# Kernel optimization log

Measured on AMD Instinct MI355X. Metric: run time of the kernel, lower is better.

Reference implementation:

```python
"""Two layers of a hybrid diffusion / flow-matching backbone (parallel head groups), run for
(i) a context pass and (ii) one denoising step, both using the same parameter arrays.

Each layer (post-norm, DeepNorm residual scaling, adaLN modulation):
  mod = SiLU(cond) @ w_ada + b_ada -> shift1, scale1, gate1, shift2, scale2, gate2
  h   = x * (1 + scale1) + shift1
  z   = h @ w_in, columns split into head groups:
        attention   : q (8 heads x 64), k, v (2 kv heads x 64); per-head RMS-norm on q, k;
                      2-D axial rotary on latent tokens only; bidirectional softmax swept in
                      128-query blocks; latent queries see [context keys ; latent keys]
        RG-LRU      : x branch (256) -> centred width-4 depthwise conv -> forward and backward
                      RG-LRU scans (separate gates / decay), summed, times GeLU(gate branch)
        chunk gMLP  : GeLU -> u, v halves (256 each); u * (W_s LN(v) + b), W_s a full 128x128
                      position-mixing matrix per channel group (4 groups), chunks of 128
  x   = LN(alpha * x + gate1 * (concat(groups) @ w_out))
  x   = LN(alpha * x + gate2 * (relu(h2 @ w_ff1 + b_ff1)^2 @ w_ff2 + b_ff2)),  h2 = x*(1+scale2)+shift2
Context tokens use cond = c_ctx and read only context tokens; latent tokens use cond = c and read
cached context keys/values and start each scan direction from that direction's final context state.

Inputs:
  x_prompt  (BATCH, SEQ, D_MODEL)           context tokens of new requests
  x_sample  (DEC_BATCH, DEC_SEQ, D_MODEL)   noisy latent tokens (grid of DEC_SEQ//GRID_W rows x GRID_W)
  c         (DEC_BATCH, D_MODEL)            conditioning vectors of the denoising requests
  cache_k   (DEC_BATCH, DEPTH, PAST_LEN, N_KV_HEADS, HEAD_DIM)  normalised context keys (no rotary)
  cache_v   (DEC_BATCH, DEPTH, PAST_LEN, N_KV_HEADS, HEAD_DIM)  context values
  state_lru (DEC_BATCH, DEPTH, 2, LRU_W)    final context RG-LRU states [forward, backward]
  c_ctx     (D_MODEL,)                      learned context conditioning vector
  followed by per-layer weights stacked on a leading DEPTH axis.
Output tuple:
  (y_prompt       (BATCH, SEQ, D_MODEL),
   y_sample       (DEC_BATCH, DEC_SEQ, D_MODEL),
   new_cache_k    (BATCH, DEPTH, SEQ, N_KV_HEADS, HEAD_DIM),
   new_cache_v    (BATCH, DEPTH, SEQ, N_KV_HEADS, HEAD_DIM),
   new_state_lru  (BATCH, DEPTH, 2, LRU_W))
"""
import jax, jax.numpy as jnp
from jax import lax

D_MODEL = 1024
BATCH = 32
SEQ = 256
DEPTH = 2
DEC_BATCH = 8
DEC_SEQ = 1024
PAST_LEN = 256

GRID_W = 64
Q_BLOCK = 128
CHUNK = 128
HEAD_DIM = 64
ATTN_W = D_MODEL // 2
N_HEADS = ATTN_W // HEAD_DIM
N_KV_HEADS = N_HEADS // 4
KV_W = N_KV_HEADS * HEAD_DIM
LRU_W = D_MODEL // 4
LRU_BLOCKS = 4
LRU_BW = LRU_W // LRU_BLOCKS
CONV_W = 4
RG_C = 8.0
MLP_W = D_MODEL // 4
MLP_GROUPS = 4
MLP_GW = MLP_W // MLP_GROUPS
MIX_W = ATTN_W + LRU_W + MLP_W
IN_W = ATTN_W + 2 * KV_W + 2 * LRU_W + 2 * MLP_W
SPLITS = (ATTN_W, ATTN_W + KV_W, ATTN_W + 2 * KV_W,
          ATTN_W + 2 * KV_W + LRU_W, ATTN_W + 2 * KV_W + 2 * LRU_W)
D_FF = 4 * D_MODEL
ROPE_THETA = 10000.0
ALPHA = (2 * DEPTH) ** 0.25
BETA = (8 * DEPTH) ** -0.25
EPS = 1e-6


def _layernorm(x, g, b):
    xf = x.astype(jnp.float32)
    mu = jnp.mean(xf, -1, keepdims=True)
    var = jnp.mean(jnp.square(xf - mu), -1, keepdims=True)
    return ((xf - mu) * lax.rsqrt(var + EPS) * g + b).astype(x.dtype)


def _rmsnorm(x, g):
    xf = x.astype(jnp.float32)
    return (xf * lax.rsqrt(jnp.mean(xf * xf, -1, keepdims=True) + EPS) * g).astype(x.dtype)


def _axial_rope(x):
    L = x.shape[1]
    rows = L // GRID_W
    pos_row = jnp.repeat(jnp.arange(rows), GRID_W).astype(jnp.float32)
    pos_col = jnp.tile(jnp.arange(GRID_W), rows).astype(jnp.float32)
    n_f = HEAD_DIM // 4
    inv = ROPE_THETA ** (-jnp.arange(n_f, dtype=jnp.float32) / n_f)
    ang = jnp.concatenate([pos_row[:, None] * inv, pos_col[:, None] * inv], -1)
    cos = jnp.cos(ang)[None, :, None, :]
    sin = jnp.sin(ang)[None, :, None, :]
    x1 = x[..., 0::2].astype(jnp.float32)
    x2 = x[..., 1::2].astype(jnp.float32)
    o = jnp.stack([x1 * cos - x2 * sin, x1 * sin + x2 * cos], -1)
    return o.reshape(x.shape).astype(x.dtype)


def _block_attention(q, k, v):
    B, Lq = q.shape[:2]
    G = N_HEADS // N_KV_HEADS
    nb = Lq // Q_BLOCK
    qb = q.reshape(B, nb, Q_BLOCK, N_KV_HEADS, G, HEAD_DIM).transpose(1, 0, 2, 3, 4, 5)
    scale = HEAD_DIM ** -0.5

    def one_block(qblk):
        s = jnp.einsum('bqkgd,btkd->bkgqt', qblk, k).astype(jnp.float32) * scale
        p = jax.nn.softmax(s, axis=-1).astype(v.dtype)
        return jnp.einsum('bkgqt,btkd->bqkgd', p, v)

    o = lax.map(one_block, qb)
    return o.transpose(1, 0, 2, 3, 4, 5).reshape(B, Lq, ATTN_W)


def _dwconv(x, w, b):
    L = x.shape[1]
    left = (CONV_W - 1) // 2
    right = CONV_W - 1 - left
    xp = jnp.pad(x, ((0, 0), (left, right), (0, 0)))
    return sum(xp[:, j:j + L] * w[j] for j in range(CONV_W)) + b


def _rglru_dir(x, wa, ba, wx, bx, lam, h0):
    B, L, _ = x.shape
    xb = x.reshape(B, L, LRU_BLOCKS, LRU_BW)
    r = jax.nn.sigmoid((jnp.einsum('blnc,ncd->blnd', xb, wa).reshape(B, L, LRU_W) + ba).astype(jnp.float32))
    i = jax.nn.sigmoid((jnp.einsum('blnc,ncd->blnd', xb, wx).reshape(B, L, LRU_W) + bx).astype(jnp.float32))
    log_a = -RG_C * jax.nn.softplus(-lam.astype(jnp.float32)) * r
    a = jnp.exp(log_a)
    u = jnp.sqrt(-jnp.expm1(2.0 * log_a)) * i * x.astype(jnp.float32)

    def combine(e1, e2):
        a1, b1 = e1
        a2, b2 = e2
        return a1 * a2, a2 * b1 + b2

    A, Bc = lax.associative_scan(combine, (a, u), axis=1)
    h = A * h0.astype(jnp.float32)[:, None, :] + Bc
    return h, h[:, -1]


def _rglru_bidir(x, lp, h0):
    hf, sf = _rglru_dir(x, lp['wa'][0], lp['ba'][0], lp['wx'][0], lp['bx'][0], lp['lam'][0], h0[:, 0])
    hb, sb = _rglru_dir(jnp.flip(x, 1), lp['wa'][1], lp['ba'][1], lp['wx'][1], lp['bx'][1],
                        lp['lam'][1], h0[:, 1])
    y = (hf + jnp.flip(hb, 1)).astype(x.dtype)
    return y, jnp.stack([sf, sb], 1).astype(x.dtype)


def _chunk_gmlp(zm, lp):
    z = jax.nn.gelu(zm)
    u, v = z[..., :MLP_W], z[..., MLP_W:]
    v = _layernorm(v, lp['mlp_g'], lp['mlp_b'])
    B, L, _ = v.shape
    vb = v.reshape(B, L // CHUNK, CHUNK, MLP_GROUPS, MLP_GW)
    s = jnp.einsum('gpq,bnqgc->bnpgc', lp['ws'], vb) + lp['bs'].T[None, None, :, :, None]
    return u * s.reshape(B, L, MLP_W)


def _mixer(h, lp, ctx):
    B, L, _ = h.shape
    z = h @ lp['w_in']
    q, k, v, xr, gr, zm = jnp.split(z, SPLITS, axis=-1)
    q = _rmsnorm(q.reshape(B, L, N_HEADS, HEAD_DIM), lp['q_g'])
    k = _rmsnorm(k.reshape(B, L, N_KV_HEADS, HEAD_DIM), lp['k_g'])
    v = v.reshape(B, L, N_KV_HEADS, HEAD_DIM)
    if ctx is None:
        attn = _block_attention(q, k, v)
        h0 = jnp.zeros((B, 2, LRU_W), h.dtype)
    else:
        ck, cv, cs = ctx
        keys = jnp.concatenate([ck, _axial_rope(k)], axis=1)
        vals = jnp.concatenate([cv, v], axis=1)
        attn = _block_attention(_axial_rope(q), keys, vals)
        h0 = cs
    xc = _dwconv(xr, lp['conv_w'], lp['conv_b'])
    y_lru, s_fin = _rglru_bidir(xc, lp, h0)
    y_lru = y_lru * jax.nn.gelu(gr)
    y_mlp = _chunk_gmlp(zm, lp)
    out = jnp.concatenate([attn, y_lru, y_mlp], axis=-1) @ lp['w_out']
    return out, k, v, s_fin


def _layer(x, mod, lp, ctx):
    sh1, sc1, g1, sh2, sc2, g2 = jnp.split(mod, 6, axis=-1)
    out, k, v, s = _mixer(x * (1 + sc1) + sh1, lp, ctx)
    x = _layernorm(ALPHA * x + g1 * out, lp['ln1_g'], lp['ln1_b'])
    hff = x * (1 + sc2) + sh2
    f = jnp.square(jax.nn.relu(hff @ lp['w_ff1'] + lp['b_ff1'])) @ lp['w_ff2'] + lp['b_ff2']
    x = _layernorm(ALPHA * x + g2 * f, lp['ln2_g'], lp['ln2_b'])
    return x, k, v, s


def setup_inputs(seed: int = 0) -> dict:
    key = jax.random.key(seed)
    ks = jax.random.split(key, 40)
    nrm = lambda i, shape, s: jax.random.normal(ks[i], shape, jnp.float32) * s
    a8 = jax.random.uniform(ks[20], (DEPTH, 2, LRU_W), jnp.float32, 0.9, 0.999)
    sig = a8 ** (1.0 / RG_C)
    lam = jnp.log(sig) - jnp.log1p(-sig)
    return {
        "x_prompt": nrm(0, (BATCH, SEQ, D_MODEL), 1.0),
        "x_sample": nrm(1, (DEC_BATCH, DEC_SEQ, D_MODEL), 1.0),
        "c": nrm(2, (DEC_BATCH, D_MODEL), 1.0),
        "cache_k": nrm(3, (DEC_BATCH, DEPTH, PAST_LEN, N_KV_HEADS, HEAD_DIM), 1.0),
        "cache_v": nrm(4, (DEC_BATCH, DEPTH, PAST_LEN, N_KV_HEADS, HEAD_DIM), 1.0),
        "state_lru": nrm(5, (DEC_BATCH, DEPTH, 2, LRU_W), 0.5),
        "c_ctx": nrm(6, (D_MODEL,), 1.0),
        "w_ada": nrm(7, (DEPTH, D_MODEL, 6 * D_MODEL), 0.5 * D_MODEL ** -0.5),
        "b_ada": nrm(8, (DEPTH, 6 * D_MODEL), 0.02),
        "w_in": nrm(9, (DEPTH, D_MODEL, IN_W), D_MODEL ** -0.5),
        "q_norm_g": 1.0 + nrm(10, (DEPTH, HEAD_DIM), 0.02),
        "k_norm_g": 1.0 + nrm(11, (DEPTH, HEAD_DIM), 0.02),
        "conv_w": nrm(12, (DEPTH, CONV_W, LRU_W), CONV_W ** -0.5),
        "conv_b": nrm(13, (DEPTH, LRU_W), 0.02),
        "lru_wa": nrm(14, (DEPTH, 2, LRU_BLOCKS, LRU_BW, LRU_BW), LRU_BW ** -0.5),
        "lru_ba": nrm(15, (DEPTH, 2, LRU_W), 0.02),
        "lru_wx": nrm(16, (DEPTH, 2, LRU_BLOCKS, LRU_BW, LRU_BW), LRU_BW ** -0.5),
        "lru_bx": nrm(17, (DEPTH, 2, LRU_W), 0.02),
        "lru_lam": lam,
        "mlp_norm_g": 1.0 + nrm(18, (DEPTH, MLP_W), 0.02),
        "mlp_norm_b": nrm(19, (DEPTH, MLP_W), 0.02),
        "mlp_ws": nrm(21, (DEPTH, MLP_GROUPS, CHUNK, CHUNK), 0.5 * CHUNK ** -0.5),
        "mlp_bs": 1.0 + nrm(22, (DEPTH, MLP_GROUPS, CHUNK), 0.02),
        "w_out": nrm(23, (DEPTH, MIX_W, D_MODEL), BETA * MIX_W ** -0.5),
        "ln1_g": 1.0 + nrm(24, (DEPTH, D_MODEL), 0.02),
        "ln1_b": nrm(25, (DEPTH, D_MODEL), 0.02),
        "w_ff1": nrm(26, (DEPTH, D_MODEL, D_FF), D_MODEL ** -0.5),
        "b_ff1": nrm(27, (DEPTH, D_FF), 0.02),
        "w_ff2": nrm(28, (DEPTH, D_FF, D_MODEL), BETA * D_FF ** -0.5),
        "b_ff2": nrm(29, (DEPTH, D_MODEL), 0.02),
        "ln2_g": 1.0 + nrm(30, (DEPTH, D_MODEL), 0.02),
        "ln2_b": nrm(31, (DEPTH, D_MODEL), 0.02),
    }


def reference(x_prompt, x_sample, c, cache_k, cache_v, state_lru, c_ctx, w_ada, b_ada, w_in,
              q_norm_g, k_norm_g, conv_w, conv_b, lru_wa, lru_ba, lru_wx, lru_bx, lru_lam,
              mlp_norm_g, mlp_norm_b, mlp_ws, mlp_bs, w_out, ln1_g, ln1_b, w_ff1, b_ff1,
              w_ff2, b_ff2, ln2_g, ln2_b):
    y_prompt = x_prompt
    y_sample = x_sample
    new_k, new_v, new_s = [], [], []
    for l in range(DEPTH):
        lp = dict(w_in=w_in[l], q_g=q_norm_g[l], k_g=k_norm_g[l], conv_w=conv_w[l], conv_b=conv_b[l],
                  wa=lru_wa[l], ba=lru_ba[l], wx=lru_wx[l], bx=lru_bx[l], lam=lru_lam[l],
                  mlp_g=mlp_norm_g[l], mlp_b=mlp_norm_b[l], ws=mlp_ws[l], bs=mlp_bs[l],
                  w_out=w_out[l], ln1_g=ln1_g[l], ln1_b=ln1_b[l], w_ff1=w_ff1[l], b_ff1=b_ff1[l],
                  w_ff2=w_ff2[l], b_ff2=b_ff2[l], ln2_g=ln2_g[l], ln2_b=ln2_b[l])
        mod_ctx = (jax.nn.silu(c_ctx) @ w_ada[l] + b_ada[l])[None, None, :]
        mod_lat = (jax.nn.silu(c) @ w_ada[l] + b_ada[l])[:, None, :]
        y_prompt, k_l, v_l, s_l = _layer(y_prompt, mod_ctx, lp, None)
        new_k.append(k_l)
        new_v.append(v_l)
        new_s.append(s_l)
        y_sample, _, _, _ = _layer(y_sample, mod_lat, lp,
                                   (cache_k[:, l], cache_v[:, l], state_lru[:, l]))
    new_cache_k = jnp.stack(new_k, axis=1)
    new_cache_v = jnp.stack(new_v, axis=1)
    new_state_lru = jnp.stack(new_s, axis=1)
    return (y_prompt, y_sample, new_cache_k, new_cache_v, new_state_lru)
```

## Files before the change

### kernel.hip

```cpp
#include <hip/hip_runtime.h>
#include <hip/hip_cooperative_groups.h>
#include <cstdio>
#include <cstdint>
namespace cg = cooperative_groups;

#ifndef MULTI_LAUNCH
#define MULTI_LAUNCH 0
#endif

typedef unsigned short bf16_t;
using bf16x8 = __attribute__((ext_vector_type(8))) short;
using f32x4 = __attribute__((ext_vector_type(4))) float;
#define DEV __device__ __forceinline__
#define VTID ((int)(threadIdx.x & 255))
#define VBID ((int)(blockIdx.x * 2 + (threadIdx.x >> 8)))
#define VNB ((int)(gridDim.x * 2))

constexpr int MT = 16384;
constexpr int NPHASE = 18;
constexpr size_t OFF_YK = 16777216, OFF_YV = OFF_YK + 2097152, OFF_ST = OFF_YV + 2097152;
constexpr float ALPHA = 1.41421356237f;
constexpr float QSCALE = 0.125f * 1.4426950408889634f;
constexpr int SMEM_BYTES = 131072;

struct Params {
  const float *x_prompt, *x_sample, *c, *cache_k, *cache_v, *state_lru, *c_ctx, *w_ada, *b_ada, *w_in,
      *q_g, *k_g, *conv_w, *conv_b, *lru_wa, *lru_ba, *lru_wx, *lru_bx, *lru_lam, *mlp_g, *mlp_b, *mlp_ws, *mlp_bs,
      *w_out, *ln1_g, *ln1_b, *w_ff1, *b_ff1, *w_ff2, *b_ff2, *ln2_g, *ln2_b;
  float* out;
  bf16_t *wt_in, *wt_out, *wt_ff1, *wt_ff2, *wt_lru;
  float *mod, *rope, *cdec;
  bf16_t *abuf;
  bf16_t *zf;
  float *au;
  bf16_t *kb_lat, *vt_lat;
  bf16_t *kb_ctx, *vt_ctx;
  unsigned *bar;
  float *rstat;
};

union U8 { uint4 u; bf16x8 v; bf16_t h[8]; unsigned w[4]; };

DEV float bf2f(bf16_t h) { return __uint_as_float(((unsigned)h) << 16); }
DEV bf16_t f2bf(float f) { unsigned u = __float_as_uint(f); u += 0x7fffu + ((u >> 16) & 1u); return (bf16_t)(u >> 16); }
DEV unsigned pack2(float a, float b) { unsigned r; asm volatile("v_cvt_pk_bf16_f32 %0, %1, %2" : "=v"(r) : "v"(a), "v"(b)); return r; }
DEV float gelu_t(float x) { float y = 0.7978845608028654f * (x + 0.044715f * x * x * x); float t = 1.f - 2.f * __builtin_amdgcn_rcpf(1.f + __expf(2.f * y)); return 0.5f * x * (1.f + t); }
DEV float sigmoidf_(float x) { return __builtin_amdgcn_rcpf(1.f + __expf(-x)); }
DEV int cond_of(int m) { return m < 8192 ? 0 : 1 + ((m - 8192) >> 10); }
DEV f32x4 mfma16(bf16x8 a, bf16x8 b, f32x4 c) { return __builtin_amdgcn_mfma_f32_16x16x32_bf16(a, b, c, 0, 0, 0); }
DEV float wave_sum(float v) {
#pragma unroll
  for (int o = 32; o >= 1; o >>= 1) v += __shfl_xor(v, o);
  return v;
}

DEV void transpose_tile(const float* __restrict__ src, bf16_t* __restrict__ dst, int lds_, int ldd, char* smem) {
  float* T = (float*)smem;
  const int tid = VTID;
#pragma unroll
  for (int i = 0; i < 4; ++i) {
    int k = (tid >> 4) + 16 * i, n4 = (tid & 15) * 4;
    float4 v = *(const float4*)(src + (size_t)k * lds_ + n4);
    T[k * 65 + n4 + 0] = v.x; T[k * 65 + n4 + 1] = v.y; T[k * 65 + n4 + 2] = v.z; T[k * 65 + n4 + 3] = v.w;
  }
  __syncthreads();
#pragma unroll
  for (int i = 0; i < 2; ++i) {
    int n = (tid >> 3) + 32 * i, k8 = (tid & 7) * 8;
    U8 o;
#pragma unroll
    for (int j = 0; j < 4; ++j) o.w[j] = pack2(T[(k8 + 2 * j) * 65 + n], T[(k8 + 2 * j + 1) * 65 + n]);
    *(uint4*)(dst + (size_t)n * ldd + k8) = o.u;
  }
  __syncthreads();
}
DEV void transpose_w(const float* __restrict__ W, bf16_t* __restrict__ Wt, int K, int N, int tk, int tn, char* smem) {
  transpose_tile(W + (size_t)(tk * 64) * N + tn * 64, Wt + (size_t)(tn * 64) * K + tk * 64, N, K, smem);
}

DEV void phase0(const Params& p, char* smem) {
  const int tid = VTID;
  const int NT0 = 192 + 2 * 2768, NITEMS = NT0 + 128 + 64 + 2;
  for (int it = VBID; it < NITEMS; it += VNB) {
    if (it < 192) {
      const int l = it / 96, n0 = (it % 96) * 64;
      float* s = (float*)smem;
      float* red = s + 9 * 1024;
      for (int idx = tid; idx < 9 * 1024; idx += 256) {
        int c = idx >> 10, k = idx & 1023;
        float v = (c == 0) ? p.c_ctx[k] : p.c[(c - 1) * 1024 + k];
        s[idx] = v / (1.f + __expf(-v));
      }
      __syncthreads();
      const int w = tid >> 6, lane = tid & 63, cq = lane & 15, ks = lane >> 4;
      const int kbase = (w * 4 + ks) * 64;
      float acc[9][4];
#pragma unroll
      for (int c = 0; c < 9; ++c) { acc[c][0] = 0.f; acc[c][1] = 0.f; acc[c][2] = 0.f; acc[c][3] = 0.f; }
      const float* wp = p.w_ada + ((size_t)l * 1024 + kbase) * 6144 + n0 + cq * 4;
      for (int kb = 0; kb < 64; kb += 16) {
        float4 wv[16];
#pragma unroll
        for (int j = 0; j < 16; ++j) wv[j] = *(const float4*)(wp + (size_t)(kb + j) * 6144);
#pragma unroll
        for (int j = 0; j < 16; ++j)
#pragma unroll
          for (int c = 0; c < 9; ++c) {
            const float sv = s[c * 1024 + kbase + kb + j];
            acc[c][0] += sv * wv[j].x; acc[c][1] += sv * wv[j].y; acc[c][2] += sv * wv[j].z; acc[c][3] += sv * wv[j].w;
          }
      }
#pragma unroll
      for (int c = 0; c < 9; ++c)
#pragma unroll
        for (int e = 0; e < 4; ++e) {
          float a = acc[c][e];
          a += __shfl_xor(a, 16); a += __shfl_xor(a, 32);
          if (ks == 0) red[(w * 9 + c) * 64 + cq * 4 + e] = a;
        }
      __syncthreads();
      for (int idx = tid; idx < 576; idx += 256) {
        int c = idx >> 6, nn = idx & 63;
        float v = red[(0 * 9 + c) * 64 + nn] + red[(1 * 9 + c) * 64 + nn] + red[(2 * 9 + c) * 64 + nn] + red[(3 * 9 + c) * 64 + nn] +
                  p.b_ada[l * 6144 + n0 + nn];
        p.mod[((size_t)l * 9 + c) * 6144 + n0 + nn] = v;
      }
      __syncthreads();
    } else if (it >= NT0 && it < NT0 + 128) {
      const int j = it - NT0, tt = j & 3, kvh = (j >> 2) & 1, l = (j >> 3) & 1, b = j >> 4;
      transpose_tile(p.cache_v + ((size_t)(b * 2 + l) * 256 + tt * 64) * 128 + kvh * 64, p.vt_lat + ((size_t)((l * 8 + b) * 2 + kvh) * 64) * 1280 + tt * 64, 128, 1280, smem);
    } else if (it >= NT0 + 128 && it < NT0 + 192) {
      const int j = it - NT0 - 128;
#pragma unroll
      for (int i = 0; i < 4; ++i) {
        const int e = (j * 1024 + i * 256 + tid) * 8;
        const int d = e & 63, kvh = (e >> 6) & 1, t = (e >> 7) & 255, l = (e >> 15) & 1, b = e >> 16;
        const float4 a0 = *(const float4*)(p.cache_k + e), a1 = *(const float4*)(p.cache_k + e + 4);
        U8 o; o.w[0] = pack2(a0.x, a0.y); o.w[1] = pack2(a0.z, a0.w); o.w[2] = pack2(a1.x, a1.y); o.w[3] = pack2(a1.z, a1.w);
        *(uint4*)(p.kb_lat + ((size_t)((l * 8 + b) * 2 + kvh) * 1280 + t) * 64 + d) = o.u;
      }
    } else if (it >= NT0 + 192) {
      if (it == NT0 + 192)
      for (int idx = tid; idx < 1024; idx += 256) {
        int pp = idx >> 4, f = idx & 15;
        float inv = powf(10000.f, -(float)f / 16.f);
        float ang = (float)pp * inv;
        float nrev = rintf(ang * 0.15915494309189535f);
        float r = fmaf(-nrev, 6.28125f, ang);
        r = fmaf(-nrev, 0.0019353071795864769f, r);
        p.rope[idx * 2 + 0] = __cosf(r);
        p.rope[idx * 2 + 1] = __sinf(r);
      }
      if (it == NT0 + 192)
      for (int idx = tid; idx < 1024; idx += 256) {
        const float xn = -p.lru_lam[idx];
        p.cdec[idx] = -8.f * (fmaxf(xn, 0.f) + log1pf(expf(-fabsf(xn))));
      }
    } else {
      int t = it - 192;
      const int l = t / 2768, r = t % 2768;
      if (r < 448) transpose_w(p.w_in + (size_t)l * 1024 * 1792, p.wt_in + (size_t)l * 1792 * 1024, 1024, 1792, r / 28, r % 28, smem);
      else if (r < 704) { int i = r - 448; transpose_w(p.w_out + (size_t)l * 1024 * 1024, p.wt_out + (size_t)l * 1024 * 1024, 1024, 1024, i / 16, i % 16, smem); }
      else if (r < 1728) { int i = r - 704; transpose_w(p.w_ff1 + (size_t)l * 1024 * 4096, p.wt_ff1 + (size_t)l * 4096 * 1024, 1024, 4096, i / 64, i % 64, smem); }
      else if (r < 2752) { int i = r - 1728; transpose_w(p.w_ff2 + (size_t)l * 4096 * 1024, p.wt_ff2 + (size_t)l * 1024 * 4096, 4096, 1024, i / 16, i % 16, smem); }
      else {
        int idx = r - 2752;
        int dir = idx >> 3, blk = (idx >> 1) & 3, mat = idx & 1;
        const float* src = (mat == 0 ? p.lru_wa : p.lru_wx) + (size_t)(((l * 2 + dir) * 4 + blk)) * 4096;
        bf16_t* dst = p.wt_lru + (size_t)((((l * 2 + dir) * 4 + blk) * 2 + mat)) * 4096;
        transpose_tile(src, dst, 64, 64, smem);
      }
    }
  }
}

DEV void ln_mod_phase(const Params& p, int l, int mode) {
  const int lane = threadIdx.x & 63, w = threadIdx.x >> 6;
  const float* lg = nullptr; const float* lb = nullptr;
  if (mode == 1) { lg = p.ln2_g + (l - 1) * 1024; lb = p.ln2_b + (l - 1) * 1024; }
  else if (mode == 2) { lg = p.ln1_g + l * 1024; lb = p.ln1_b + l * 1024; }
  else if (mode == 3) { lg = p.ln2_g + l * 1024; lb = p.ln2_b + l * 1024; }
  const int shoff = (mode == 2) ? 3072 : 0;
  const int mstride = gridDim.x * 8;
  float4 nv[4];
  {
    const int m = blockIdx.x * 8 + w;
    const float* src = (mode == 0) ? ((m < 8192) ? p.x_prompt + (size_t)m * 1024 : p.x_sample + (size_t)(m - 8192) * 1024) : p.out + (size_t)m * 1024;
#pragma unroll
    for (int i = 0; i < 4; ++i) nv[i] = *(const float4*)(src + i * 256 + lane * 4);
  }
  for (int m = blockIdx.x * 8 + w; m < MT; m += mstride) {
    float4 v[4];
#pragma unroll
    for (int i = 0; i < 4; ++i) v[i] = nv[i];
    {
      const int mn = (m + mstride < MT) ? m + mstride : m;
      const float* src = (mode == 0) ? ((mn < 8192) ? p.x_prompt + (size_t)mn * 1024 : p.x_sample + (size_t)(mn - 8192) * 1024) : p.out + (size_t)mn * 1024;
#pragma unroll
      for (int i = 0; i < 4; ++i) nv[i] = *(const float4*)(src + i * 256 + lane * 4);
    }
    if (mode != 0) {
      float s = 0.f;
#pragma unroll
      for (int i = 0; i < 4; ++i) s += v[i].x + v[i].y + v[i].z + v[i].w;
      const float mean = wave_sum(s) * (1.f / 1024.f);
      float s2 = 0.f;
#pragma unroll
      for (int i = 0; i < 4; ++i) { float a = v[i].x - mean, b = v[i].y - mean, c = v[i].z - mean, d = v[i].w - mean; s2 += a * a + b * b + c * c + d * d; }
      const float rstd = rsqrtf(wave_sum(s2) * (1.f / 1024.f) + 1e-6f);
#pragma unroll
      for (int i = 0; i < 4; ++i) {
        float4 g = *(const float4*)(lg + i * 256 + lane * 4), b = *(const float4*)(lb + i * 256 + lane * 4);
        v[i].x = (v[i].x - mean) * rstd * g.x + b.x; v[i].y = (v[i].y - mean) * rstd * g.y + b.y;
        v[i].z = (v[i].z - mean) * rstd * g.z + b.z; v[i].w = (v[i].w - mean) * rstd * g.w + b.w;
        if (mode == 3) *(float4*)(p.out + (size_t)m * 1024 + i * 256 + lane * 4) = v[i];
      }
      if (mode != 3 && lane == 0) *(float2*)(p.rstat + (size_t)m * 2) = make_float2(mean, rstd);
    }
    if (mode != 3) {
      const float* md = p.mod + ((size_t)l * 9 + cond_of(m)) * 6144 + shoff;
#pragma unroll
      for (int i = 0; i < 4; ++i) {
        float4 sh = *(const float4*)(md + i * 256 + lane * 4), sc = *(const float4*)(md + 1024 + i * 256 + lane * 4);
        uint2 o;
        o.x = pack2(v[i].x * (1.f + sc.x) + sh.x, v[i].y * (1.f + sc.y) + sh.y);
        o.y = pack2(v[i].z * (1.f + sc.z) + sh.z, v[i].w * (1.f + sc.w) + sh.w);
        *(uint2*)(p.abuf + (size_t)m * 1024 + i * 256 + lane * 4) = o;
      }
    }
  }
}

#define LAS3 __attribute__((address_space(3)))
namespace g8 {
constexpr int BM = 256, BK = 64, HALF = 128, HTB = HALF * BK * 2, NXCD = 8, WGM = 8;
DEV int lds_byte(int r, int c) { const int st = (r >> 4) * 2 + (c >> 5), rr = r & 15, cc = c & 31, ob = rr * 64 + cc * 2; return st * 1024 + (ob ^ (((ob >> 9) & 1) << 5)); }
DEV void stage_rc(int b, int& R, int& C) { const int st = b / 1024, sb = b % 1024, swz = sb ^ (((sb >> 9) & 1) << 5); R = (st >> 1) * 16 + swz / 64; C = (st & 1) * 32 + (swz % 64) / 2; }
DEV bool unit_of(int i, int nM, int nN, int& pm, int& pn) {
  const int nwg = nM * nN;
  const long L = (long)i * gridDim.x + blockIdx.x; if (L >= nwg) return false;
  int wgid = (int)L; { const int q = nwg / NXCD, r = nwg % NXCD, xcd = wgid % NXCD, off = wgid / NXCD; wgid = (xcd < r ? xcd * (q + 1) : r * (q + 1) + (xcd - r) * q) + off; }
  const int nig = WGM * nN, gid = wgid / nig, fm = gid * WGM, gsz = (nM - fm) < WGM ? (nM - fm) : WGM;
  pm = fm + ((wgid % nig) % gsz); pn = (wgid % nig) / gsz; return true;
}
}

template <int EPI>
DEV void gemm_epilogue(const Params& p, int l, f32x4 (&acc)[2][2][4][2], int pm, int pn, int wr, int wc, int fr, int fq) {
  const int brow = pm * 256, bcol = pn * 256;
  const float* md = p.mod + ((size_t)l * 9 + cond_of(brow)) * 6144;
#pragma unroll
  for (int bj = 0; bj < 2; ++bj)
#pragma unroll
    for (int n = 0; n < 2; ++n) {
      const int col = bcol + bj * 128 + wc * 32 + n * 16 + fq * 4;
      float4 gate = make_float4(0.f, 0.f, 0.f, 0.f), bias = make_float4(0.f, 0.f, 0.f, 0.f);
      if (EPI == 2) gate = *(const float4*)(md + 2048 + col);
      if (EPI == 3) bias = *(const float4*)(p.b_ff1 + l * 4096 + col);
      if (EPI == 4) { gate = *(const float4*)(md + 5120 + col); bias = *(const float4*)(p.b_ff2 + l * 1024 + col); }
#pragma unroll
      for (int ai = 0; ai < 2; ++ai)
#pragma unroll
        for (int m = 0; m < 4; ++m) {
          const int row = brow + ai * 128 + wr * 64 + m * 16 + fr;
          const f32x4 v = acc[ai][bj][m][n];
          if (EPI == 1) {
            uint2 o; o.x = pack2(v[0], v[1]); o.y = pack2(v[2], v[3]);
            *(uint2*)(p.zf + (size_t)row * 1792 + col) = o;
          } else if (EPI == 2) {
            const float* xs = (l == 0) ? ((row < 8192) ? p.x_prompt + (size_t)row * 1024 : p.x_sample + (size_t)(row - 8192) * 1024) : p.out + (size_t)row * 1024;
            const float4 x = *(const float4*)(xs + col);
            *(float4*)(p.out + (size_t)row * 1024 + col) = make_float4(ALPHA * x.x + gate.x * v[0], ALPHA * x.y + gate.y * v[1], ALPHA * x.z + gate.z * v[2], ALPHA * x.w + gate.w * v[3]);
          } else if (EPI == 3) {
            const float t0 = fmaxf(v[0] + bias.x, 0.f), t1 = fmaxf(v[1] + bias.y, 0.f), t2 = fmaxf(v[2] + bias.z, 0.f), t3 = fmaxf(v[3] + bias.w, 0.f);
            uint2 o; o.x = pack2(t0 * t0, t1 * t1); o.y = pack2(t2 * t2, t3 * t3);
            *(uint2*)(p.zf + (size_t)row * 4096 + col) = o;
          } else {
            float* xo = p.out + (size_t)row * 1024 + col;
            const float4 x = *(const float4*)xo;
            *(float4*)xo = make_float4(ALPHA * x.x + gate.x * (v[0] + bias.x), ALPHA * x.y + gate.y * (v[1] + bias.y), ALPHA * x.z + gate.z * (v[2] + bias.z), ALPHA * x.w + gate.w * (v[3] + bias.w));
          }
        }
    }
}

template <int EPI>
DEV void gemm_epilogue_lnres(const Params& p, int l, f32x4 (&acc)[2][2][4][2], int pm, int pn, int wr, int wc, int fr, int fq) {
  const int brow = pm * 256, bcol = pn * 256;
  const float* md = p.mod + ((size_t)l * 9 + cond_of(brow)) * 6144;
  float mean[2][4], rstd[2][4];
  {
    const unsigned so = (unsigned)(brow + wr * 64 + fr) * 2u;
#pragma unroll
    for (int ai = 0; ai < 2; ++ai)
#pragma unroll
      for (int m = 0; m < 4; ++m) { const float2 t = *(const float2*)(p.rstat + (so + (unsigned)((ai * 128 + m * 16) * 2))); mean[ai][m] = t.x; rstd[ai][m] = t.y; }
  }
  const float* lg = (EPI == 2) ? p.ln2_g + (l - 1) * 1024 : p.ln1_g + l * 1024;
  const float* lb = (EPI == 2) ? p.ln2_b + (l - 1) * 1024 : p.ln1_b + l * 1024;
  const unsigned co = (unsigned)(bcol + wc * 32 + fq * 4);
  const unsigned ro = (unsigned)(brow + wr * 64 + fr) * 1024u + co;
#pragma unroll
  for (int bj = 0; bj < 2; ++bj)
#pragma unroll
    for (int n = 0; n < 2; ++n) {
      unsigned col = co + (unsigned)(bj * 128 + n * 16), rb = ro + (unsigned)(bj * 128 + n * 16);
      asm volatile("" : "+v"(col), "+v"(rb));
      float4 gate, bias = make_float4(0.f, 0.f, 0.f, 0.f);
      if (EPI == 2) gate = *(const float4*)(md + 2048 + col);
      else { gate = *(const float4*)(md + 5120 + col); bias = *(const float4*)(p.b_ff2 + l * 1024 + col); }
      const float4 g4 = *(const float4*)(lg + col), b4 = *(const float4*)(lb + col);
#pragma unroll
      for (int ai = 0; ai < 2; ++ai)
#pragma unroll
        for (int m = 0; m < 4; ++m) {
          float* xo = p.out + (rb + (unsigned)((ai * 128 + m * 16) * 1024));
          const float4 x = *(const float4*)xo;
          const float mu = mean[ai][m], rr = rstd[ai][m];
          const f32x4 v = acc[ai][bj][m][n];
          const float x0 = (x.x - mu) * rr * g4.x + b4.x, x1 = (x.y - mu) * rr * g4.y + b4.y, x2 = (x.z - mu) * rr * g4.z + b4.z, x3 = (x.w - mu) * rr * g4.w + b4.w;
          *(float4*)xo = make_float4(ALPHA * x0 + gate.x * (v[0] + bias.x), ALPHA * x1 + gate.y * (v[1] + bias.y), ALPHA * x2 + gate.z * (v[2] + bias.z), ALPHA * x3 + gate.w * (v[3] + bias.w));
        }
      __builtin_amdgcn_sched_barrier(0);
    }
}

template <int EPI>
DEV void gemm_phase(const Params& p, int l, const bf16_t* Ag, const bf16_t* Btg, int N, int K, LAS3 unsigned char* lds) {
  using namespace g8;
  const int tid = threadIdx.x, wid = __builtin_amdgcn_readfirstlane(tid >> 6), lane = tid & 63, wr = wid >> 2, wc = wid & 3, fr = lane & 15, fq = lane >> 4;
  const int nt = K / BK, nM = MT / BM, nN = N / BM;
  unsigned voff[2];
#pragma unroll
  for (int i = 0; i < 2; ++i) { int R, C; stage_rc(tid * 16 + i * 8192, R, C); voff[i] = (unsigned)(R * K + C) * 2u; }
  const size_t kstep = (size_t)(BK * 2);
  const size_t hstep = (size_t)HALF * K * 2;
  const size_t tstep = 2 * hstep;
  const unsigned ldsw = (unsigned)wid * 1024u;
  const int aoff = lds_byte(wr * 64 + fr, fq * 8), boff = lds_byte(wc * 32 + fr, fq * 8);
#define PG8_SA(b, h) (((b) * 2 + (h)) * HTB)
#define PG8_SB(b, h) ((4 + (b) * 2 + (h)) * HTB)
#define PG8_STAGE(bufoff, gbase) do { _Pragma("unroll") for (int _i = 0; _i < 2; ++_i) \
    __builtin_amdgcn_global_load_lds((const unsigned*)((const char*)(gbase) + voff[_i]), (LAS3 unsigned*)(lds + (bufoff) + ldsw + _i * 8192), 16, 0, 0); } while (0)
#define PG8_LDA(dst, b, h) do { _Pragma("unroll") for (int m = 0; m < 4; ++m) _Pragma("unroll") for (int k = 0; k < 2; ++k) dst[m][k] = *(const LAS3 bf16x8*)(lds + PG8_SA(b, h) + aoff + m * 2048 + k * 1024); } while (0)
#define PG8_LDB(dst, b, h) do { _Pragma("unroll") for (int n = 0; n < 2; ++n) _Pragma("unroll") for (int k = 0; k < 2; ++k) dst[n][k] = *(const LAS3 bf16x8*)(lds + PG8_SB(b, h) + boff + n * 2048 + k * 1024); } while (0)
#define PG8_MMA(ai, bj, At_, Bt_) do { __builtin_amdgcn_s_setprio(1); _Pragma("unroll") for (int m = 0; m < 4; ++m) _Pragma("unroll") for (int n = 0; n < 2; ++n) _Pragma("unroll") for (int k = 0; k < 2; ++k) \
    acc[ai][bj][m][n] = __builtin_amdgcn_mfma_f32_16x16x32_bf16(Bt_[n][k], At_[m][k], acc[ai][bj][m][n], 0, 0, 0); __builtin_amdgcn_s_setprio(0); } while (0)
#define PG8_WAIT_V(n) asm volatile("s_waitcnt vmcnt(" #n ")" ::: "memory")
#define PG8_WAIT_L(n) asm volatile("s_waitcnt lgkmcnt(" #n ")" ::: "memory")
#define PG8_BAR __builtin_amdgcn_s_barrier()
#define PG8_SCHED __builtin_amdgcn_sched_barrier(0)
  int cpm, cpn, npm = 0, npn = 0, ui = 0;
  if (!unit_of(0, nM, nN, cpm, cpn)) return;
  f32x4 acc[2][2][4][2];
#pragma unroll
  for (int a = 0; a < 2; ++a)
#pragma unroll
    for (int b = 0; b < 2; ++b)
#pragma unroll
      for (int m = 0; m < 4; ++m)
#pragma unroll
        for (int n = 0; n < 2; ++n) acc[a][b][m][n] = (f32x4){0.f, 0.f, 0.f, 0.f};
  bf16x8 At[4][2], B0[2][2], B1[2][2];
  const char* cA = (const char*)Ag + (size_t)cpm * tstep; const char* cB = (const char*)Btg + (size_t)cpn * tstep;
  PG8_STAGE(PG8_SB(0, 0), cB); PG8_STAGE(PG8_SA(0, 0), cA); PG8_STAGE(PG8_SB(0, 1), cB + hstep); PG8_STAGE(PG8_SA(0, 1), cA + hstep);
  if (wr == 1) PG8_BAR;
  PG8_WAIT_V(4); PG8_BAR;
  PG8_STAGE(PG8_SB(1, 0), cB + kstep); PG8_STAGE(PG8_SA(1, 0), cA + kstep); PG8_STAGE(PG8_SB(1, 1), cB + hstep + kstep);
  PG8_WAIT_V(6); PG8_BAR;
  for (;;) {
    const bool has_next = unit_of(ui + 1, nM, nN, npm, npn);
    const char* nA = has_next ? (const char*)Ag + (size_t)npm * tstep : cA; const char* nB = has_next ? (const char*)Btg + (size_t)npn * tstep : cB;
    for (int t = 0; t < nt; t += 2) {
      const bool last = (t == nt - 2);
      const char* a1 = cA + (size_t)(t + 1) * kstep;
      const char* a2 = last ? nA : cA + (size_t)(t + 2) * kstep; const char* b2 = last ? nB : cB + (size_t)(t + 2) * kstep;
      const char* a3 = a2 + kstep; const char* b3 = b2 + kstep;
      PG8_LDB(B0, 0, 0); PG8_SCHED; PG8_LDA(At, 0, 0); PG8_STAGE(PG8_SA(1, 1), a1 + hstep);
      PG8_WAIT_L(8); PG8_BAR; PG8_WAIT_L(0); PG8_MMA(0, 0, At, B0); PG8_BAR; PG8_SCHED;
      PG8_LDB(B1, 0, 1); PG8_STAGE(PG8_SB(0, 0), b2);
      PG8_BAR; PG8_WAIT_L(0); PG8_MMA(0, 1, At, B1); PG8_BAR;
      PG8_LDA(At, 0, 1); PG8_STAGE(PG8_SA(0, 0), a2);
      PG8_BAR; PG8_WAIT_L(0); PG8_MMA(1, 0, At, B0); PG8_BAR; PG8_SCHED;
      PG8_STAGE(PG8_SB(0, 1), b2 + hstep);
      PG8_WAIT_V(6); PG8_BAR; PG8_MMA(1, 1, At, B1); PG8_BAR;
      PG8_LDB(B0, 1, 0); PG8_SCHED; PG8_LDA(At, 1, 0); PG8_STAGE(PG8_SA(0, 1), a2 + hstep);
      PG8_WAIT_L(8); PG8_BAR; PG8_WAIT_L(0); PG8_MMA(0, 0, At, B0); PG8_BAR; PG8_SCHED;
      PG8_LDB(B1, 1, 1); PG8_STAGE(PG8_SB(1, 0), b3);
      PG8_BAR; PG8_WAIT_L(0); PG8_MMA(0, 1, At, B1); PG8_BAR;
      PG8_LDA(At, 1, 1); PG8_STAGE(PG8_SA(1, 0), a3);
      PG8_BAR; PG8_WAIT_L(0); PG8_MMA(1, 0, At, B0); PG8_BAR; PG8_SCHED;
      PG8_STAGE(PG8_SB(1, 1), b3 + hstep);
      PG8_WAIT_V(6); PG8_BAR; PG8_MMA(1, 1, At, B1); PG8_BAR;
    }
    if (EPI == 4 || (EPI == 2 && l > 0)) gemm_epilogue_lnres<EPI>(p, l, acc, cpm, cpn, wr, wc, fr, fq);
    else gemm_epilogue<EPI>(p, l, acc, cpm, cpn, wr, wc, fr, fq);
    if (!has_next) break;
#pragma unroll
    for (int a = 0; a < 2; ++a)
#pragma unroll
      for (int b = 0; b < 2; ++b)
#pragma unroll
        for (int m = 0; m < 4; ++m)
#pragma unroll
          for (int n = 0; n < 2; ++n) acc[a][b][m][n] = (f32x4){0.f, 0.f, 0.f, 0.f};
    cpm = npm; cpn = npn; cA = nA; cB = nB; ++ui;
  }
  PG8_WAIT_V(0);
  if (wr == 0) PG8_BAR;
  PG8_BAR;
#undef PG8_SA
#undef PG8_SB
#undef PG8_STAGE
#undef PG8_LDA
#undef PG8_LDB
#undef PG8_MMA
#undef PG8_WAIT_V
#undef PG8_WAIT_L
#undef PG8_BAR
#undef PG8_SCHED
}

DEV void rope8(float (&v)[8], int d0, int prow, int pcol, const float* __restrict__ rope) {
  const int pp = (d0 < 32) ? prow : pcol;
#pragma unroll
  for (int i = 0; i < 4; ++i) {
    const int f = ((d0 >> 1) + i) & 15;
    const float cs = rope[(pp * 16 + f) * 2], sn = rope[(pp * 16 + f) * 2 + 1];
    const float x1 = v[2 * i], x2 = v[2 * i + 1];
    v[2 * i] = x1 * cs - x2 * sn; v[2 * i + 1] = x1 * sn + x2 * cs;
  }
}

DEV void prep_token_row(const Params& p, int l, int m, int lane, uint4 c1, uint4 c2, uint4 c3) {
  bf16_t* zr = p.zf + (size_t)m * 1792;
  const bool lat = m >= 8192;
  const int pos = lat ? ((m - 8192) & 1023) : (m & 255);
  const int prow = pos >> 6, pcol = pos & 63;
  const int d0 = (lane & 7) * 8;
  {
    U8 u; u.u = c1;
    float v[8]; float ss = 0.f;
#pragma unroll
    for (int j = 0; j < 8; ++j) { v[j] = bf2f(u.h[j]); ss += v[j] * v[j]; }
    ss += __shfl_xor(ss, 1); ss += __shfl_xor(ss, 2); ss += __shfl_xor(ss, 4);
    const float rinv = rsqrtf(ss * (1.f / 64.f) + 1e-6f);
#pragma unroll
    for (int j = 0; j < 8; ++j) v[j] = v[j] * rinv * p.q_g[l * 64 + d0 + j];
    if (lat) rope8(v, d0, prow, pcol, p.rope);
#pragma unroll
    for (int j = 0; j < 4; ++j) u.w[j] = pack2(v[2 * j] * QSCALE, v[2 * j + 1] * QSCALE);
    *(uint4*)(zr + lane * 8) = u.u;
  }
  {
    const int col = lane < 32 ? 512 + lane * 8 : 1024 + (lane - 32) * 8;
    U8 u; u.u = c2;
    float v[8]; float ss = 0.f;
#pragma unroll
    for (int j = 0; j < 8; ++j) { v[j] = bf2f(u.h[j]); ss += v[j] * v[j]; }
    ss += __shfl_xor(ss, 1); ss += __shfl_xor(ss, 2); ss += __shfl_xor(ss, 4);
    if (lane < 16) {
      const float rinv = rsqrtf(ss * (1.f / 64.f) + 1e-6f);
#pragma unroll
      for (int j = 0; j < 8; ++j) v[j] = v[j] * rinv * p.k_g[l * 64 + d0 + j];
      if (!lat) {
        float* o = p.out + OFF_YK + ((((size_t)(m >> 8)) * 2 + l) * 256 + pos) * 128 + lane * 8;
        *(float4*)o = make_float4(v[0], v[1], v[2], v[3]); *(float4*)(o + 4) = make_float4(v[4], v[5], v[6], v[7]);
      } else rope8(v, d0, prow, pcol, p.rope);
#pragma unroll
      for (int j = 0; j < 4; ++j) u.w[j] = pack2(v[2 * j], v[2 * j + 1]);
      const int kvh = lane >> 3;
      bf16_t* kd = lat ? p.kb_lat + ((size_t)((l * 8 + ((m - 8192) >> 10)) * 2 + kvh) * 1280 + 256 + pos) * 64 + d0
                       : p.kb_ctx + ((size_t)((m >> 8) * 2 + kvh) * 256 + pos) * 64 + d0;
      *(uint4*)kd = u.u;
    } else if (lane < 32) {
      if (!lat) {
        float* o = p.out + OFF_YV + ((((size_t)(m >> 8)) * 2 + l) * 256 + pos) * 128 + (lane - 16) * 8;
        *(float4*)o = make_float4(v[0], v[1], v[2], v[3]); *(float4*)(o + 4) = make_float4(v[4], v[5], v[6], v[7]);
      }
      const int kvh = (lane - 16) >> 3;
      bf16_t* vd; int T;
      if (lat) { T = 1280; vd = p.vt_lat + ((size_t)((l * 8 + ((m - 8192) >> 10)) * 2 + kvh) * 64 + d0) * 1280 + 256 + pos; }
      else { T = 256; vd = p.vt_ctx + ((size_t)((m >> 8) * 2 + kvh) * 64 + d0) * 256 + pos; }
#pragma unroll
      for (int j = 0; j < 8; ++j) vd[(size_t)j * T] = u.h[j];
    } else {
#pragma unroll
      for (int j = 0; j < 4; ++j) u.w[j] = pack2(gelu_t(v[2 * j]), gelu_t(v[2 * j + 1]));
      *(uint4*)(zr + col) = u.u;
    }
  }
  {
    const int col = 1280 + lane * 8;
    U8 u; u.u = c3;
    float v[8]; float s = 0.f;
#pragma unroll
    for (int j = 0; j < 8; ++j) { v[j] = gelu_t(bf2f(u.h[j])); s += v[j]; }
#pragma unroll
    for (int o = 1; o <= 16; o <<= 1) s += __shfl_xor(s, o);
    const float mean = s * (1.f / 256.f);
    float s2 = 0.f;
#pragma unroll
    for (int j = 0; j < 8; ++j) { float d = v[j] - mean; s2 += d * d; }
#pragma unroll
    for (int o = 1; o <= 16; o <<= 1) s2 += __shfl_xor(s2, o);
    if (lane >= 32) {
      const float rstd = rsqrtf(s2 * (1.f / 256.f) + 1e-6f);
      const int ch = (lane - 32) * 8;
#pragma unroll
      for (int j = 0; j < 8; ++j) v[j] = (v[j] - mean) * rstd * p.mlp_g[l * 256 + ch + j] + p.mlp_b[l * 256 + ch + j];
    }
#pragma unroll
    for (int j = 0; j < 4; ++j) u.w[j] = pack2(v[2 * j], v[2 * j + 1]);
    *(uint4*)(zr + col) = u.u;
  }
}

template <bool REV>
DEV void tile_scan(float (&a)[4][4], float (&u)[4][4], int lane) {
  const int q = lane >> 4;
  float C = 0.f, CP = 1.f;
  const int src1 = (REV ? lane + 16 : lane - 16) & 63;
  const int src2 = (REV ? lane + 32 : lane - 32) & 63;
  const int srcT = (lane & 15) + (REV ? 0 : 48);
  const bool c1 = REV ? (q <= 2) : (q >= 1);
  const bool c2 = REV ? (q <= 1) : (q >= 2);
  const bool first = REV ? (q == 3) : (q == 0);
#pragma unroll
  for (int mi = 0; mi < 4; ++mi) {
    const int mt = REV ? 3 - mi : mi;
    float P = 1.f, H = 0.f, pl[4], hl[4];
#pragma unroll
    for (int ri = 0; ri < 4; ++ri) {
      const int r = REV ? 3 - ri : ri;
      H = a[mt][r] * H + u[mt][r]; P *= a[mt][r]; pl[r] = P; hl[r] = H;
    }
    float Pi = P, Hi = H;
    float Pp = __shfl(Pi, src1), Hp = __shfl(Hi, src1);
    if (c1) { Hi = Pi * Hp + Hi; Pi = Pi * Pp; }
    Pp = __shfl(Pi, src2); Hp = __shfl(Hi, src2);
    if (c2) { Hi = Pi * Hp + Hi; Pi = Pi * Pp; }
    float Pe = __shfl(Pi, src1), He = __shfl(Hi, src1);
    if (first) { Pe = 1.f; He = 0.f; }
    const float hin = Pe * C + He, pin = Pe * CP;
#pragma unroll
    for (int r = 0; r < 4; ++r) { u[mt][r] = pl[r] * hin + hl[r]; a[mt][r] = pl[r] * pin; }
    const float Pt = __shfl(Pi, srcT), Ht = __shfl(Hi, srcT);
    C = Pt * C + Ht; CP = Pt * CP;
  }
}

DEV void lru_gate_item(const Params& p, int l, int item, char* smem) {
  const int tid = VTID, lane = tid & 63, w = tid >> 6;
  const int tile = item >> 2, blk = item & 3;
  const int m0 = tile * 64;
  int ms, L;
  if (m0 < 8192) { ms = m0 & ~255; L = 256; } else { ms = 8192 + ((m0 - 8192) & ~1023); L = 1024; }
  const int dir = w >> 1, half = w & 1, q = lane >> 4, c15 = lane & 15;
  const bf16_t* wt = p.wt_lru + (size_t)((((l * 2 + dir) * 4 + blk) * 2)) * 4096;
  bf16x8 bfr[2][2][2];
#pragma unroll
  for (int mat = 0; mat < 2; ++mat)
#pragma unroll
    for (int j = 0; j < 2; ++j)
#pragma unroll
      for (int s = 0; s < 2; ++s) bfr[mat][j][s] = *(const bf16x8*)(wt + mat * 4096 + (half * 32 + j * 16 + c15) * 64 + s * 32 + q * 8);
  float* xs = (float*)smem;
  float* xcf = xs + 67 * 64;
  bf16_t* xcb = (bf16_t*)(xcf + 64 * 64);
  for (int idx = tid; idx < 67 * 8; idx += 256) {
    const int rr = idx >> 3, cc = idx & 7;
    const int m = m0 - 1 + rr;
    float v[8];
    if (m >= ms && m < ms + L) {
      U8 u; u.u = *(const uint4*)(p.zf + (size_t)m * 1792 + 768 + blk * 64 + cc * 8);
#pragma unroll
      for (int j = 0; j < 8; ++j) v[j] = bf2f(u.h[j]);
    } else {
#pragma unroll
      for (int j = 0; j < 8; ++j) v[j] = 0.f;
    }
#pragma unroll
    for (int j = 0; j < 8; ++j) xs[rr * 64 + cc * 8 + j] = v[j];
  }
  __syncthreads();
  {
    const int ch = tid & 63, Cg = blk * 64 + ch;
    const float w0 = p.conv_w[(l * 4 + 0) * 256 + Cg], w1 = p.conv_w[(l * 4 + 1) * 256 + Cg], w2 = p.conv_w[(l * 4 + 2) * 256 + Cg],
                w3 = p.conv_w[(l * 4 + 3) * 256 + Cg], cb = p.conv_b[l * 256 + Cg];
#pragma unroll 4
    for (int tt = 0; tt < 16; ++tt) {
      const int t = (tid >> 6) * 16 + tt;
      const float v = cb + w0 * xs[t * 64 + ch] + w1 * xs[(t + 1) * 64 + ch] + w2 * xs[(t + 2) * 64 + ch] + w3 * xs[(t + 3) * 64 + ch];
      xcf[t * 64 + ch] = v; xcb[t * 72 + ch] = f2bf(v);
    }
  }
  __syncthreads();
  f32x4 acc[2][4][2];
#pragma unroll
  for (int mat = 0; mat < 2; ++mat)
#pragma unroll
    for (int mt = 0; mt < 4; ++mt)
#pragma unroll
      for (int j = 0; j < 2; ++j) acc[mat][mt][j] = f32x4{0.f, 0.f, 0.f, 0.f};
#pragma unroll
  for (int mt = 0; mt < 4; ++mt)
#pragma unroll
    for (int s = 0; s < 2; ++s) {
      const bf16x8 af = *(const bf16x8*)(xcb + (mt * 16 + c15) * 72 + s * 32 + q * 8);
#pragma unroll
      for (int mat = 0; mat < 2; ++mat)
#pragma unroll
        for (int j = 0; j < 2; ++j) acc[mat][mt][j] = mfma16(af, bfr[mat][j][s], acc[mat][mt][j]);
    }
  float* PCp = p.au + (size_t)(dir * 2 + 0) * MT * 256;
  float* HLp = p.au + (size_t)(dir * 2 + 1) * MT * 256;
#pragma unroll
  for (int j = 0; j < 2; ++j) {
    const int ch = half * 32 + j * 16 + c15, Cg = blk * 64 + ch, pidx = (l * 2 + dir) * 256 + Cg;
    const float ba = p.lru_ba[pidx], bx = p.lru_bx[pidx];
    const float cdec = p.cdec[pidx];
    float a[4][4], u[4][4];
#pragma unroll
    for (int mt = 0; mt < 4; ++mt)
#pragma unroll
      for (int r = 0; r < 4; ++r) {
        const int t = mt * 16 + q * 4 + r;
        const float rg = sigmoidf_(acc[0][mt][j][r] + ba), ig = sigmoidf_(acc[1][mt][j][r] + bx);
        const float la = cdec * rg;
        a[mt][r] = __expf(la);
        const float x2 = 2.f * la;
        const float em = (x2 < -0.25f) ? 1.f - __expf(x2) : -x2 * (1.f + x2 * (0.5f + x2 * (1.f / 6.f + x2 * (1.f / 24.f + x2 * (1.f / 120.f + x2 * (1.f / 720.f))))));
        u[mt][r] = __builtin_amdgcn_sqrtf(em) * ig * xcf[t * 64 + ch];
      }
    if (dir == 0) tile_scan<false>(a, u, lane); else tile_scan<true>(a, u, lane);
#pragma unroll
    for (int mt = 0; mt < 4; ++mt)
#pragma unroll
      for (int r = 0; r < 4; ++r) {
        const size_t m = m0 + mt * 16 + q * 4 + r;
        PCp[m * 256 + Cg] = a[mt][r]; HLp[m * 256 + Cg] = u[mt][r];
      }
  }
  __syncthreads();
}

DEV void attn_item(const Params& p, int l, int it, char* sm) {
  const int tid = threadIdx.x, lane = tid & 63, w = tid >> 6, q = lane >> 4, c15 = lane & 15;
  int h, ms, nkt, T; const bf16_t* Kg; const bf16_t* Vg;
  if (it < 512) {
    const int b = it >> 6, qb = it & 7; h = (it >> 3) & 7; ms = 8192 + b * 1024 + qb * 128; nkt = 10; T = 1280;
    Kg = p.kb_lat + (size_t)((l * 8 + b) * 2 + (h >> 2)) * 1280 * 64; Vg = p.vt_lat + (size_t)((l * 8 + b) * 2 + (h >> 2)) * 64 * 1280;
  } else {
    const int i2 = it - 512, b = i2 >> 4, qb = i2 & 1; h = (i2 >> 1) & 7; ms = b * 256 + qb * 128; nkt = 2; T = 256;
    Kg = p.kb_ctx + (size_t)(b * 2 + (h >> 2)) * 256 * 64; Vg = p.vt_ctx + (size_t)(b * 2 + (h >> 2)) * 64 * 256;
  }
  const int kc0 = tid, kc1 = tid + 512;
  const int vd0 = tid >> 4, vk = (tid & 15) * 8;
  const int vpos = ((tid & 15) >> 2) * 32 + 16 * (tid & 1) + 4 * ((tid & 3) >> 1);
  const bf16_t* vg0 = Vg + (size_t)vd0 * T + vk;
  const bf16_t* vg1 = Vg + (size_t)(vd0 + 32) * T + vk;
  uint4 rk0, rk1, rv0, rv1;
#define ATT_LOAD(kt) do { rk0 = *(const uint4*)(Kg + (size_t)(kt) * 8192 + kc0 * 8); rk1 = *(const uint4*)(Kg + (size_t)(kt) * 8192 + kc1 * 8); \
    rv0 = *(const uint4*)(vg0 + (kt) * 128); rv1 = *(const uint4*)(vg1 + (kt) * 128); } while (0)
#define ATT_STORE(buf) do { bf16_t* Ks_ = (bf16_t*)(sm + (buf) * 36864); bf16_t* Vs_ = Ks_ + 9216; \
    *(uint4*)(Ks_ + (kc0 >> 3) * 72 + (kc0 & 7) * 8) = rk0; *(uint4*)(Ks_ + (kc1 >> 3) * 72 + (kc1 & 7) * 8) = rk1; \
    *(uint2*)(Vs_ + vd0 * 136 + vpos) = make_uint2(rv0.x, rv0.y); *(uint2*)(Vs_ + vd0 * 136 + vpos + 8) = make_uint2(rv0.z, rv0.w); \
    *(uint2*)(Vs_ + (vd0 + 32) * 136 + vpos) = make_uint2(rv1.x, rv1.y); *(uint2*)(Vs_ + (vd0 + 32) * 136 + vpos + 8) = make_uint2(rv1.z, rv1.w); } while (0)
  ATT_LOAD(0);
  const int mq = ms + w * 16;
  bf16x8 qf[2];
#pragma unroll
  for (int s = 0; s < 2; ++s) qf[s] = *(const bf16x8*)(p.zf + (size_t)(mq + c15) * 1792 + h * 64 + s * 32 + q * 8);
  ATT_STORE(0);
  if (nkt > 1) ATT_LOAD(1);
  __syncthreads();
  f32x4 o[4];
  float mrow = -1e30f, lrow = 0.f;
#pragma unroll
  for (int j = 0; j < 4; ++j) o[j] = f32x4{0.f, 0.f, 0.f, 0.f};
  for (int kt = 0; kt < nkt; ++kt) {
    const int cur = kt & 1;
    const bf16_t* Ks = (const bf16_t*)(sm + cur * 36864);
    const bf16_t* Vs = Ks + 9216;
    f32x4 s4[8];
    {
      bf16x8 kf[8][2];
#pragma unroll
      for (int jn = 0; jn < 8; ++jn)
#pragma unroll
        for (int s = 0; s < 2; ++s) kf[jn][s] = *(const bf16x8*)(Ks + (jn * 16 + c15) * 72 + s * 32 + q * 8);
      __builtin_amdgcn_sched_barrier(0);
#pragma unroll
      for (int jn = 0; jn < 8; ++jn) s4[jn] = mfma16(kf[jn][0], qf[0], f32x4{0.f, 0.f, 0.f, 0.f});
#pragma unroll
      for (int jn = 0; jn < 8; ++jn) s4[jn] = mfma16(kf[jn][1], qf[1], s4[jn]);
      __builtin_amdgcn_sched_barrier(0);
    }
    U8 vf[4][4];
#pragma unroll
    for (int jn = 0; jn < 4; ++jn)
#pragma unroll
      for (int ks = 0; ks < 4; ++ks) {
        vf[jn][ks].u = *(const uint4*)(Vs + (jn * 16 + c15) * 136 + ks * 32 + q * 8);
      }
    __builtin_amdgcn_sched_barrier(0);
    float mx = s4[0][0];
#pragma unroll
    for (int jn = 0; jn < 8; ++jn)
#pragma unroll
      for (int r = 0; r < 4; ++r) mx = fmaxf(mx, s4[jn][r]);
    mx = fmaxf(mx, __shfl_xor(mx, 16)); mx = fmaxf(mx, __shfl_xor(mx, 32));
    const float mnew = fmaxf(mrow, mx);
    const float alpha = __builtin_amdgcn_exp2f(mrow - mnew);
    mrow = mnew;
    float ls = 0.f;
#pragma unroll
    for (int jn = 0; jn < 8; ++jn)
#pragma unroll
      for (int r = 0; r < 4; ++r) { const float pv = __builtin_amdgcn_exp2f(s4[jn][r] - mnew); s4[jn][r] = pv; ls += pv; }
    lrow = lrow * alpha + ls;
#pragma unroll
    for (int jn = 0; jn < 4; ++jn) { o[jn][0] *= alpha; o[jn][1] *= alpha; o[jn][2] *= alpha; o[jn][3] *= alpha; }
    U8 pb[4];
#pragma unroll
    for (int ks = 0; ks < 4; ++ks) {
      pb[ks].w[0] = pack2(s4[2 * ks][0], s4[2 * ks][1]); pb[ks].w[1] = pack2(s4[2 * ks][2], s4[2 * ks][3]);
      pb[ks].w[2] = pack2(s4[2 * ks + 1][0], s4[2 * ks + 1][1]); pb[ks].w[3] = pack2(s4[2 * ks + 1][2], s4[2 * ks + 1][3]);
    }
#pragma unroll
    for (int ks = 0; ks < 4; ++ks)
#pragma unroll
      for (int jn = 0; jn < 4; ++jn) o[jn] = mfma16(vf[jn][ks].v, pb[ks].v, o[jn]);
    if (kt + 1 < nkt) {
      ATT_STORE(cur ^ 1);
      if (kt + 2 < nkt) ATT_LOAD(kt + 2);
    }
    __syncthreads();
  }
#undef ATT_LOAD
#undef ATT_STORE
  float lt = lrow;
  lt += __shfl_xor(lt, 16); lt += __shfl_xor(lt, 32);
  const float inv = 1.f / lt;
  bf16_t* orow = p.abuf + (size_t)(mq + c15) * 1024 + h * 64 + q * 4;
#pragma unroll
  for (int jn = 0; jn < 4; ++jn) {
    uint2 ov; ov.x = pack2(o[jn][0] * inv, o[jn][1] * inv); ov.y = pack2(o[jn][2] * inv, o[jn][3] * inv);
    *(uint2*)(orow + jn * 16) = ov;
  }
}

DEV void gmlp_item(const Params& p, int l, int it, char* smem) {
  const int tid = VTID, lane = tid & 63, w = tid >> 6, q = lane >> 4, c15 = lane & 15;
  const int chunk = it >> 2, g = it & 3, m0 = chunk * 128;
  bf16_t* vt = (bf16_t*)smem;
  const float* wsg = p.mlp_ws + (size_t)(l * 4 + g) * 16384;
  float4 wa[2][4][2];
#pragma unroll
  for (int nt = 0; nt < 2; ++nt)
#pragma unroll
    for (int s = 0; s < 4; ++s) {
      const float* ap = wsg + ((2 * w + nt) * 16 + c15) * 128 + s * 32 + q * 8;
      wa[nt][s][0] = *(const float4*)ap; wa[nt][s][1] = *(const float4*)(ap + 4);
    }
  uint4 vin[4];
#pragma unroll
  for (int i = 0; i < 4; ++i) { const int id = tid + 256 * i; vin[i] = *(const uint4*)(p.zf + (size_t)(m0 + (id >> 3)) * 1792 + 1536 + g * 64 + (id & 7) * 8); }
#pragma unroll
  for (int i = 0; i < 4; ++i) {
    const int id = tid + 256 * i, qq = id >> 3, cc = id & 7;
    U8 v; v.u = vin[i];
#pragma unroll
    for (int j = 0; j < 8; ++j) vt[(cc * 8 + j) * 136 + qq] = v.h[j];
  }
  __syncthreads();
  f32x4 acc[4][2];
#pragma unroll
  for (int mt = 0; mt < 4; ++mt)
#pragma unroll
    for (int nt = 0; nt < 2; ++nt) acc[mt][nt] = f32x4{0.f, 0.f, 0.f, 0.f};
#pragma unroll
  for (int s = 0; s < 4; ++s) {
    bf16x8 af[4];
#pragma unroll
    for (int mt = 0; mt < 4; ++mt) af[mt] = *(const bf16x8*)(vt + (mt * 16 + c15) * 136 + s * 32 + q * 8);
#pragma unroll
    for (int nt = 0; nt < 2; ++nt) {
      U8 bb;
      bb.w[0] = pack2(wa[nt][s][0].x, wa[nt][s][0].y); bb.w[1] = pack2(wa[nt][s][0].z, wa[nt][s][0].w);
      bb.w[2] = pack2(wa[nt][s][1].x, wa[nt][s][1].y); bb.w[3] = pack2(wa[nt][s][1].z, wa[nt][s][1].w);
#pragma unroll
      for (int mt = 0; mt < 4; ++mt) acc[mt][nt] = mfma16(af[mt], bb.v, acc[mt][nt]);
    }
  }
#pragma unroll
  for (int nt = 0; nt < 2; ++nt) {
    const int pp = (2 * w + nt) * 16 + c15;
    const size_t m = m0 + pp;
    const float bsv = p.mlp_bs[(l * 4 + g) * 128 + pp];
#pragma unroll
    for (int mt = 0; mt < 4; ++mt) {
      const int c = mt * 16 + q * 4;
      const uint2 uu = *(const uint2*)(p.zf + m * 1792 + 1280 + g * 64 + c);
      const float u0 = __uint_as_float(uu.x << 16), u1 = __uint_as_float(uu.x & 0xffff0000u), u2 = __uint_as_float(uu.y << 16), u3 = __uint_as_float(uu.y & 0xffff0000u);
      uint2 o; o.x = pack2(u0 * (acc[mt][nt][0] + bsv), u1 * (acc[mt][nt][1] + bsv)); o.y = pack2(u2 * (acc[mt][nt][2] + bsv), u3 * (acc[mt][nt][3] + bsv));
      *(uint2*)(p.abuf + m * 1024 + 768 + g * 64 + c) = o;
    }
  }
  __syncthreads();
}

DEV void lru_apply_item(const Params& p, int l, int ti2) {
  const int C = VTID;
  const int ti = ti2 >> 1, th = (ti2 & 1) * 32;
  const int m0 = ti * 64;
  int ms, L, b; bool lat = m0 >= 8192;
  if (!lat) { ms = m0 & ~255; L = 256; b = m0 >> 8; } else { ms = 8192 + ((m0 - 8192) & ~1023); L = 1024; b = (m0 - 8192) >> 10; }
  const int k = (m0 - ms) >> 6, nt = L >> 6;
  const float* PCf = p.au; const float* HLf = p.au + (size_t)MT * 256;
  const float* PCb = p.au + (size_t)2 * MT * 256; const float* HLb = p.au + (size_t)3 * MT * 256;
  float cf = lat ? p.state_lru[((size_t)(b * 2 + l) * 2 + 0) * 256 + C] : 0.f;
  float cb = lat ? p.state_lru[((size_t)(b * 2 + l) * 2 + 1) * 256 + C] : 0.f;
  {
    float pc[15], hl[15];
#pragma unroll
    for (int i = 0; i < 15; ++i) {
      const bool act = i < k;
      const size_t e = (size_t)(ms + 64 * i + 63) * 256 + C;
      pc[i] = act ? PCf[e] : 1.f; hl[i] = act ? HLf[e] : 0.f;
    }
#pragma unroll
    for (int i = 0; i < 15; ++i) cf = pc[i] * cf + hl[i];
  }
  {
    float pc[15], hl[15];
#pragma unroll
    for (int i = 0; i < 15; ++i) {
      const int tix = nt - 1 - i;
      const bool act = tix > k;
      const size_t e = (size_t)(ms + 64 * tix) * 256 + C;
      pc[i] = act ? PCb[e] : 1.f; hl[i] = act ? HLb[e] : 0.f;
    }
#pragma unroll
    for (int i = 0; i < 15; ++i) cb = pc[i] * cb + hl[i];
  }
  float hf_last = 0.f, hb_first = 0.f;
#pragma unroll 16
  for (int t = th; t < th + 32; ++t) {
    const size_t m = m0 + t;
    const float hf = PCf[m * 256 + C] * cf + HLf[m * 256 + C];
    const float hb = PCb[m * 256 + C] * cb + HLb[m * 256 + C];
    const float g = bf2f(p.zf[m * 1792 + 1024 + C]);
    p.abuf[m * 1024 + 512 + C] = f2bf((hf + hb) * g);
    if (t == 0) hb_first = hb;
    if (t == 63) hf_last = hf;
  }
  if (!lat) {
    if (k == nt - 1 && th == 32) p.out[OFF_ST + ((size_t)(b * 2 + l) * 2 + 0) * 256 + C] = hf_last;
    if (k == 0 && th == 0) p.out[OFF_ST + ((size_t)(b * 2 + l) * 2 + 1) * 256 + C] = hb_first;
  }
}

DEV void mixer_phase(const Params& p, int l, char* smem_raw, char* smem) {
  for (int it = blockIdx.x; it < 1024; it += gridDim.x) attn_item(p, l, it, smem_raw);
  const int NITEMS = 512 + 512;
  for (int it = VBID; it < NITEMS; it += VNB) {
    if (it < 512) lru_apply_item(p, l, it);
    else gmlp_item(p, l, it - 512, smem);
  }
}

DEV void prep_phase_full(const Params& p, int l, char* smem) {
  for (int it = VBID; it < 1024; it += VNB) lru_gate_item(p, l, it, smem);
  const int lane = threadIdx.x & 63, mstride = gridDim.x * 8;
  int m = blockIdx.x * 8 + (threadIdx.x >> 6);
  const int c2off = lane < 32 ? 512 + lane * 8 : 1024 + (lane - 32) * 8;
  uint4 n1, n2, n3;
  { const bf16_t* zr = p.zf + (size_t)m * 1792; n1 = *(const uint4*)(zr + lane * 8); n2 = *(const uint4*)(zr + c2off); n3 = *(const uint4*)(zr + 1280 + lane * 8); }
  for (; m < MT; m += mstride) {
    const uint4 c1 = n1, c2 = n2, c3 = n3;
    const int mn = (m + mstride < MT) ? m + mstride : m;
    { const bf16_t* zr = p.zf + (size_t)mn * 1792; n1 = *(const uint4*)(zr + lane * 8); n2 = *(const uint4*)(zr + c2off); n3 = *(const uint4*)(zr + 1280 + lane * 8); }
    prep_token_row(p, l, m, lane, c1, c2, c3);
  }
}


#define XB_TMO      128
#define XB_XCNT(j)  (256  + 64 * (j))
#define XB_XSUB(j)  (1280 + 64 * (j))
#define XB_XGEN(j)  (2304 + 64 * (j))
#define XB_TOP      3328
#define XB_TOPGEN   3392
#define XCD_BAR_WORDS 3456
#define XB_SPIN_CAP (1u << 18)
#define LAS __attribute__((address_space(3)))
DEV unsigned xb_ld(unsigned* p) { return __hip_atomic_load(p, __ATOMIC_RELAXED, __HIP_MEMORY_SCOPE_AGENT); }
DEV unsigned xb_add(unsigned* p, unsigned v) { return __hip_atomic_fetch_add(p, v, __ATOMIC_RELAXED, __HIP_MEMORY_SCOPE_AGENT); }
DEV unsigned xb_xcc_id() { return (unsigned)__builtin_amdgcn_s_getreg((3 << 11) | 20) & 0xFu; }
#define XB_SPIN(cond, bar) do { unsigned _sp = 0; while (cond) { __builtin_amdgcn_s_sleep(1); \
    if ((++_sp & 255u) == 0u) { if (xb_ld(&(bar)[XB_TMO])) break; if (_sp > XB_SPIN_CAP) { atomicAdd(&(bar)[XB_TMO], 1u); break; } } } } while (0)
struct XcdBarrier { unsigned* bar; unsigned x; volatile LAS unsigned* st; };
DEV XcdBarrier xcd_barrier_post(unsigned* bar, volatile LAS unsigned* st) {
  XcdBarrier b; b.bar = bar; b.x = xb_xcc_id(); b.st = st;
  if (threadIdx.x == 0) (void)xb_add(&bar[XB_XCNT(b.x)], 1u);
  return b;
}
DEV void xcd_barrier_complete(unsigned* bar, unsigned x, unsigned& nloc, unsigned& nx) {
  const unsigned G = gridDim.x * gridDim.y * gridDim.z;
  unsigned sum, cnt, mine, sp = 0u;
  for (;;) {
    sum = 0u; cnt = 0u; mine = 0u;
#pragma unroll
    for (unsigned j = 0; j < 16; ++j) { const unsigned c = xb_ld(&bar[XB_XCNT(j)]); sum += c; cnt += (c > 0u) ? 1u : 0u; mine = (j == x) ? c : mine; }
    if (sum == G) break;
    __builtin_amdgcn_s_sleep(1);
    if ((++sp & 255u) == 0u) { if (xb_ld(&bar[XB_TMO])) break; if (sp > XB_SPIN_CAP) { atomicAdd(&bar[XB_TMO], 1u); break; } }
  }
  nloc = mine > 0u ? mine : 1u; nx = cnt > 0u ? cnt : 1u;
}
DEV void xcd_barrier(const XcdBarrier& b) {
  asm volatile("s_waitcnt vmcnt(0)" ::: "memory");
  __syncthreads();
  if (threadIdx.x == 0) {
    unsigned* bar = b.bar;
    __builtin_amdgcn_s_waitcnt(0);
    unsigned nloc = b.st[0], nx = b.st[1];
    if (nloc == 0u) { xcd_barrier_complete(bar, b.x, nloc, nx); b.st[0] = nloc; b.st[1] = nx; }
    const unsigned old = xb_add(&bar[XB_XSUB(b.x)], 1u);
    const unsigned gen = old / nloc;
    if (old + 1u == (gen + 1u) * nloc) {
      __builtin_amdgcn_fence(__ATOMIC_RELEASE, "agent");
      asm volatile("s_waitcnt vmcnt(0)" ::: "memory");
      const unsigned og = xb_add(&bar[XB_TOP], 1u);
      const unsigned tg = og / nx;
      if (og + 1u == (tg + 1u) * nx) xb_add(&bar[XB_TOPGEN], 1u);
      else XB_SPIN(xb_ld(&bar[XB_TOPGEN]) == tg, bar);
      __builtin_amdgcn_fence(__ATOMIC_ACQUIRE, "agent");
      xb_add(&bar[XB_XGEN(b.x)], 1u);
      asm volatile("s_waitcnt vmcnt(0)" ::: "memory");
    } else {
      XB_SPIN(xb_ld(&bar[XB_XGEN(b.x)]) == gen, bar);
      __builtin_amdgcn_fence(__ATOMIC_ACQUIRE, "agent");
      asm volatile("s_waitcnt vmcnt(0)" ::: "memory");
    }
  }
  __syncthreads();
}

#define PH(i, call) if (ph_lo <= (i) && (i) < ph_hi) { if ((i) > ph_lo) xcd_barrier(xb); call; }
#define LAYER(l, b) \
  PH(b + 0, ln_mod_phase(p, l, l == 0 ? 0 : 1)) \
  PH(b + 1, gemm_phase<1>(p, l, p.abuf, p.wt_in + (size_t)l * 1792 * 1024, 1792, 1024, (LAS3 unsigned char*)smem_raw)) \
  PH(b + 2, prep_phase_full(p, l, smem)) \
  PH(b + 3, mixer_phase(p, l, smem_raw, smem)) \
  PH(b + 4, gemm_phase<2>(p, l, p.abuf, p.wt_out + (size_t)l * 1024 * 1024, 1024, 1024, (LAS3 unsigned char*)smem_raw)) \
  PH(b + 5, ln_mod_phase(p, l, 2)) \
  PH(b + 6, gemm_phase<3>(p, l, p.abuf, p.wt_ff1 + (size_t)l * 4096 * 1024, 4096, 1024, (LAS3 unsigned char*)smem_raw)) \
  PH(b + 7, gemm_phase<4>(p, l, p.zf, p.wt_ff2 + (size_t)l * 1024 * 4096, 1024, 4096, (LAS3 unsigned char*)smem_raw))

__global__ void __launch_bounds__(512, 2) mega_kernel(Params p, int ph_lo, int ph_hi) {
  extern __shared__ __attribute__((aligned(16))) char smem_raw[];
  char* smem = smem_raw + (threadIdx.x >> 8) * 65536;
  __shared__ uint4 xb_words;
  if (threadIdx.x == 0) xb_words = make_uint4(0u, 0u, 0u, 0u);
  __syncthreads();
  XcdBarrier xb = xcd_barrier_post(p.bar, (volatile LAS unsigned*)&xb_words);
  if (ph_hi > 1000) { cg::grid_group grid = cg::this_grid(); grid.sync(); }
  PH(0, phase0(p, smem))
  LAYER(0, 1)
  LAYER(1, 9)
  PH(17, ln_mod_phase(p, 1, 3))
}

extern "C" void kernel_launch(void* const* d_in, const int* in_sizes, int n_in, void* d_out, int out_size, void* d_ws, size_t ws_size,
                              hipStream_t stream) {
  static int grid_blocks = 0;
  if (!grid_blocks) {
    int dev = 0, cus = 0, per_cu = 0;
    hipGetDevice(&dev);
    hipDeviceGetAttribute(&cus, hipDeviceAttributeMultiprocessorCount, dev);
    hipFuncSetAttribute((const void*)mega_kernel, hipFuncAttributeMaxDynamicSharedMemorySize, SMEM_BYTES);
    hipOccupancyMaxActiveBlocksPerMultiprocessor(&per_cu, (const void*)mega_kernel, 512, SMEM_BYTES);
    if (per_cu < 1) per_cu = 1;
    if (per_cu > 1) per_cu = 1;
    grid_blocks = cus * per_cu;
  }
  Params p{};
  const float** pin = (const float**)&p;
  for (int i = 0; i < 32; ++i) pin[i] = (const float*)d_in[i];
  p.out = (float*)d_out;
  char* ws = (char*)d_ws;
  size_t off = 0;
  p.bar = (unsigned*)(ws + off); off += 16384;
  p.rstat = (float*)(ws + off); off += (size_t)MT * 2 * 4;
  p.kb_lat = (bf16_t*)(ws + off); off += (size_t)2 * 8 * 2 * 1280 * 64 * 2;
  p.vt_lat = (bf16_t*)(ws + off); off += (size_t)2 * 8 * 2 * 1280 * 64 * 2;
  p.kb_ctx = (bf16_t*)(ws + off); off += (size_t)32 * 2 * 256 * 64 * 2;
  p.vt_ctx = (bf16_t*)(ws + off); off += (size_t)32 * 2 * 256 * 64 * 2;
  p.wt_in = (bf16_t*)(ws + off); off += (size_t)2 * 1792 * 1024 * 2;
  p.wt_out = (bf16_t*)(ws + off); off += (size_t)2 * 1024 * 1024 * 2;
  p.wt_ff1 = (bf16_t*)(ws + off); off += (size_t)2 * 4096 * 1024 * 2;
  p.wt_ff2 = (bf16_t*)(ws + off); off += (size_t)2 * 4096 * 1024 * 2;
  p.wt_lru = (bf16_t*)(ws + off); off += (size_t)64 * 4096 * 2;
  p.mod = (float*)(ws + off); off += (size_t)2 * 9 * 6144 * 4;
  p.rope = (float*)(ws + off); off += (size_t)2048 * 4;
  p.cdec = (float*)(ws + off); off += (size_t)1024 * 4;
  p.abuf = (bf16_t*)(ws + off); off += (size_t)MT * 1024 * 2;
  p.zf = (bf16_t*)(ws + off);
  p.au = (float*)(ws + off + (size_t)MT * 1792 * 2);
  off += (size_t)MT * 4096 * 2;
  if (off > ws_size) { fprintf(stderr, "workspace too small: need %zu have %zu\n", off, ws_size); return; }
  (void)hipMemsetAsync(p.bar, 0, XCD_BAR_WORDS * 4, stream);
#if MULTI_LAUNCH
  for (int ph = 0; ph < NPHASE; ++ph) {
    hipLaunchKernelGGL(mega_kernel, dim3(grid_blocks), dim3(512), SMEM_BYTES, stream, p, ph, ph + 1);
  }
#else
  int lo = 0, hi = NPHASE;
  void* args[] = {&p, &lo, &hi};
  hipError_t e = hipLaunchCooperativeKernel((void*)mega_kernel, dim3(grid_blocks), dim3(512), args, SMEM_BYTES, stream);
  if (e != hipSuccess) fprintf(stderr, "cooperative launch failed: %s (grid %d)\n", hipGetErrorString(e), grid_blocks);
#endif
}
```

Baseline: 1.392 ms.

## Fuse q-norm/rope and GeLU into consumers, split attention KV across waves, pipeline transposes

Several changes at once. Q RMS-norm and rotary move out of the per-token prep pass into the attention kernel. GeLU on the u half and on the RG-LRU gate is applied where those values are consumed, so prep now only handles k, v and the v-half LN. Attention now has each wave pair split the 128-key tile between two waves (kh) and process two 16-query subtiles, then merge the partial softmax states through shared memory. Weight transposes move into a separate software-pipelined loop that prefetches the next tile, and one scheduler barrier is dropped. These aim to cut prep-phase memory traffic and raise MFMA reuse, at the cost of an extra merge sync and more register pressure.

```diff
diff --git a/kernel.hip b/kernel.hip
--- a/kernel.hip
+++ b/kernel.hip
@@ -78,9 +78,73 @@
   transpose_tile(W + (size_t)(tk * 64) * N + tn * 64, Wt + (size_t)(tn * 64) * K + tk * 64, N, K, smem);
 }
 
+DEV void tr_desc(const Params& p, int t, const float*& src, int& lds_, bf16_t*& dst, int& ldd) {
+  if (t < 2 * 2768) {
+    const int l = t / 2768, r = t % 2768;
+    const float* W; bf16_t* Wt; int K, N, tk, tn;
+    if (r < 448) { W = p.w_in + (size_t)l * 1024 * 1792; Wt = p.wt_in + (size_t)l * 1792 * 1024; K = 1024; N = 1792; tk = r / 28; tn = r % 28; }
+    else if (r < 704) { const int i = r - 448; W = p.w_out + (size_t)l * 1024 * 1024; Wt = p.wt_out + (size_t)l * 1024 * 1024; K = 1024; N = 1024; tk = i / 16; tn = i % 16; }
+    else if (r < 1728) { const int i = r - 704; W = p.w_ff1 + (size_t)l * 1024 * 4096; Wt = p.wt_ff1 + (size_t)l * 4096 * 1024; K = 1024; N = 4096; tk = i / 64; tn = i % 64; }
+    else if (r < 2752) { const int i = r - 1728; W = p.w_ff2 + (size_t)l * 4096 * 1024; Wt = p.wt_ff2 + (size_t)l * 1024 * 4096; K = 4096; N = 1024; tk = i / 16; tn = i % 16; }
+    else {
+      const int idx = r - 2752, dir = idx >> 3, blk = (idx >> 1) & 3, mat = idx & 1;
+      src = (mat == 0 ? p.lru_wa : p.lru_wx) + (size_t)(((l * 2 + dir) * 4 + blk)) * 4096; lds_ = 64;
+      dst = p.wt_lru + (size_t)((((l * 2 + dir) * 4 + blk) * 2 + mat)) * 4096; ldd = 64; return;
+    }
+    src = W + (size_t)(tk * 64) * N + tn * 64; lds_ = N; dst = Wt + (size_t)(tn * 64) * K + tk * 64; ldd = K;
+  } else {
+    const int j = t - 2 * 2768, tt = j & 3, kvh = (j >> 2) & 1, l = (j >> 3) & 1, b = j >> 4;
+    src = p.cache_v + ((size_t)(b * 2 + l) * 256 + tt * 64) * 128 + kvh * 64; lds_ = 128;
+    dst = p.vt_lat + ((size_t)((l * 8 + b) * 2 + kvh) * 64) * 1280 + tt * 64; ldd = 1280;
+  }
+}
+
+DEV void transpose_all(const Params& p, char* smem) {
+  constexpr int NTR = 2 * 2768 + 128;
+  float* T = (float*)smem;
+  const int tid = VTID, kr = tid >> 4, n4 = (tid & 15) * 4;
+  int t = VBID;
+  if (t >= NTR) return;
+  const float* src; bf16_t* dst; int lds_, ldd;
+  tr_desc(p, t, src, lds_, dst, ldd);
+  float4 cur[4];
+#pragma unroll
+  for (int i = 0; i < 4; ++i) cur[i] = *(const float4*)(src + (size_t)(kr + 16 * i) * lds_ + n4);
+  while (t < NTR) {
+    const int tn = t + VNB;
+    const float* nsrc = src; bf16_t* ndst = dst; int nlds = lds_, nldd = ldd;
+    float4 nxt[4];
+    if (tn < NTR) {
+      tr_desc(p, tn, nsrc, nlds, ndst, nldd);
+#pragma unroll
+      for (int i = 0; i < 4; ++i) nxt[i] = *(const float4*)(nsrc + (size_t)(kr + 16 * i) * nlds + n4);
+    }
+#pragma unroll
+    for (int i = 0; i < 4; ++i) {
+      const int k = kr + 16 * i;
+      T[k * 65 + n4 + 0] = cur[i].x; T[k * 65 + n4 + 1] = cur[i].y; T[k * 65 + n4 + 2] = cur[i].z; T[k * 65 + n4 + 3] = cur[i].w;
+    }
+    __syncthreads();
+#pragma unroll
+    for (int i = 0; i < 2; ++i) {
+      const int n = (tid >> 3) + 32 * i, k8 = (tid & 7) * 8;
+      U8 o;
+#pragma unroll
+      for (int j = 0; j < 4; ++j) o.w[j] = pack2(T[(k8 + 2 * j) * 65 + n], T[(k8 + 2 * j + 1) * 65 + n]);
+      *(uint4*)(dst + (size_t)n * ldd + k8) = o.u;
+    }
+    __syncthreads();
+    if (tn < NTR) {
+#pragma unroll
+      for (int i = 0; i < 4; ++i) cur[i] = nxt[i];
+    }
+    src = nsrc; dst = ndst; lds_ = nlds; ldd = nldd; t = tn;
+  }
+}
+
 DEV void phase0(const Params& p, char* smem) {
   const int tid = VTID;
-  const int NT0 = 192 + 2 * 2768, NITEMS = NT0 + 128 + 64 + 2;
+  const int NT0 = 192 - 128, NITEMS = 192 + 64 + 2;
   for (int it = VBID; it < NITEMS; it += VNB) {
     if (it < 192) {
       const int l = it / 96, n0 = (it % 96) * 64;
@@ -126,9 +190,6 @@
         p.mod[((size_t)l * 9 + c) * 6144 + n0 + nn] = v;
       }
       __syncthreads();
-    } else if (it >= NT0 && it < NT0 + 128) {
-      const int j = it - NT0, tt = j & 3, kvh = (j >> 2) & 1, l = (j >> 3) & 1, b = j >> 4;
-      transpose_tile(p.cache_v + ((size_t)(b * 2 + l) * 256 + tt * 64) * 128 + kvh * 64, p.vt_lat + ((size_t)((l * 8 + b) * 2 + kvh) * 64) * 1280 + tt * 64, 128, 1280, smem);
     } else if (it >= NT0 + 128 && it < NT0 + 192) {
       const int j = it - NT0 - 128;
 #pragma unroll
@@ -156,22 +217,9 @@
         const float xn = -p.lru_lam[idx];
         p.cdec[idx] = -8.f * (fmaxf(xn, 0.f) + log1pf(expf(-fabsf(xn))));
       }
-    } else {
-      int t = it - 192;
-      const int l = t / 2768, r = t % 2768;
-      if (r < 448) transpose_w(p.w_in + (size_t)l * 1024 * 1792, p.wt_in + (size_t)l * 1792 * 1024, 1024, 1792, r / 28, r % 28, smem);
-      else if (r < 704) { int i = r - 448; transpose_w(p.w_out + (size_t)l * 1024 * 1024, p.wt_out + (size_t)l * 1024 * 1024, 1024, 1024, i / 16, i % 16, smem); }
-      else if (r < 1728) { int i = r - 704; transpose_w(p.w_ff1 + (size_t)l * 1024 * 4096, p.wt_ff1 + (size_t)l * 4096 * 1024, 1024, 4096, i / 64, i % 64, smem); }
-      else if (r < 2752) { int i = r - 1728; transpose_w(p.w_ff2 + (size_t)l * 4096 * 1024, p.wt_ff2 + (size_t)l * 1024 * 4096, 4096, 1024, i / 16, i % 16, smem); }
-      else {
-        int idx = r - 2752;
-        int dir = idx >> 3, blk = (idx >> 1) & 3, mat = idx & 1;
-        const float* src = (mat == 0 ? p.lru_wa : p.lru_wx) + (size_t)(((l * 2 + dir) * 4 + blk)) * 4096;
-        bf16_t* dst = p.wt_lru + (size_t)((((l * 2 + dir) * 4 + blk) * 2 + mat)) * 4096;
-        transpose_tile(src, dst, 64, 64, smem);
-      }
-    }
-  }
+    }
+  }
+  transpose_all(p, smem);
 }
 
 DEV void ln_mod_phase(const Params& p, int l, int mode) {
@@ -321,7 +369,6 @@
           const float x0 = (x.x - mu) * rr * g4.x + b4.x, x1 = (x.y - mu) * rr * g4.y + b4.y, x2 = (x.z - mu) * rr * g4.z + b4.z, x3 = (x.w - mu) * rr * g4.w + b4.w;
           *(float4*)xo = make_float4(ALPHA * x0 + gate.x * (v[0] + bias.x), ALPHA * x1 + gate.y * (v[1] + bias.y), ALPHA * x2 + gate.z * (v[2] + bias.z), ALPHA * x3 + gate.w * (v[3] + bias.w));
         }
-      __builtin_amdgcn_sched_barrier(0);
     }
 }
 
@@ -432,87 +479,58 @@
   }
 }
 
-DEV void prep_token_row(const Params& p, int l, int m, int lane, uint4 c1, uint4 c2, uint4 c3) {
+DEV void prep_token_row(const Params& p, int l, int m, int lane, uint4 c) {
   bf16_t* zr = p.zf + (size_t)m * 1792;
   const bool lat = m >= 8192;
   const int pos = lat ? ((m - 8192) & 1023) : (m & 255);
   const int prow = pos >> 6, pcol = pos & 63;
   const int d0 = (lane & 7) * 8;
-  {
-    U8 u; u.u = c1;
-    float v[8]; float ss = 0.f;
-#pragma unroll
-    for (int j = 0; j < 8; ++j) { v[j] = bf2f(u.h[j]); ss += v[j] * v[j]; }
-    ss += __shfl_xor(ss, 1); ss += __shfl_xor(ss, 2); ss += __shfl_xor(ss, 4);
+  U8 u; u.u = c;
+  float v[8], gl[8]; float ss = 0.f, sg = 0.f;
+#pragma unroll
+  for (int j = 0; j < 8; ++j) { v[j] = bf2f(u.h[j]); ss += v[j] * v[j]; gl[j] = gelu_t(v[j]); sg += gl[j]; }
+  ss += __shfl_xor(ss, 1); ss += __shfl_xor(ss, 2); ss += __shfl_xor(ss, 4);
+#pragma unroll
+  for (int o = 1; o <= 16; o <<= 1) sg += __shfl_xor(sg, o);
+  const float mean = sg * (1.f / 256.f);
+  float s2 = 0.f;
+#pragma unroll
+  for (int j = 0; j < 8; ++j) { const float d = gl[j] - mean; s2 += d * d; }
+#pragma unroll
+  for (int o = 1; o <= 16; o <<= 1) s2 += __shfl_xor(s2, o);
+  if (lane < 16) {
     const float rinv = rsqrtf(ss * (1.f / 64.f) + 1e-6f);
 #pragma unroll
-    for (int j = 0; j < 8; ++j) v[j] = v[j] * rinv * p.q_g[l * 64 + d0 + j];
-    if (lat) rope8(v, d0, prow, pcol, p.rope);
-#pragma unroll
-    for (int j = 0; j < 4; ++j) u.w[j] = pack2(v[2 * j] * QSCALE, v[2 * j + 1] * QSCALE);
-    *(uint4*)(zr + lane * 8) = u.u;
-  }
-  {
-    const int col = lane < 32 ? 512 + lane * 8 : 1024 + (lane - 32) * 8;
-    U8 u; u.u = c2;
-    float v[8]; float ss = 0.f;
-#pragma unroll
-    for (int j = 0; j < 8; ++j) { v[j] = bf2f(u.h[j]); ss += v[j] * v[j]; }
-    ss += __shfl_xor(ss, 1); ss += __shfl_xor(ss, 2); ss += __shfl_xor(ss, 4);
-    if (lane < 16) {
-      const float rinv = rsqrtf(ss * (1.f / 64.f) + 1e-6f);
-#pragma unroll
-      for (int j = 0; j < 8; ++j) v[j] = v[j] * rinv * p.k_g[l * 64 + d0 + j];
-      if (!lat) {
-        float* o = p.out + OFF_YK + ((((size_t)(m >> 8)) * 2 + l) * 256 + pos) * 128 + lane * 8;
-        *(float4*)o = make_float4(v[0], v[1], v[2], v[3]); *(float4*)(o + 4) = make_float4(v[4], v[5], v[6], v[7]);
-      } else rope8(v, d0, prow, pcol, p.rope);
-#pragma unroll
-      for (int j = 0; j < 4; ++j) u.w[j] = pack2(v[2 * j], v[2 * j + 1]);
-      const int kvh = lane >> 3;
-      bf16_t* kd = lat ? p.kb_lat + ((size_t)((l * 8 + ((m - 8192) >> 10)) * 2 + kvh) * 1280 + 256 + pos) * 64 + d0
-                       : p.kb_ctx + ((size_t)((m >> 8) * 2 + kvh) * 256 + pos) * 64 + d0;
-      *(uint4*)kd = u.u;
-    } else if (lane < 32) {
-      if (!lat) {
-        float* o = p.out + OFF_YV + ((((size_t)(m >> 8)) * 2 + l) * 256 + pos) * 128 + (lane - 16) * 8;
-        *(float4*)o = make_float4(v[0], v[1], v[2], v[3]); *(float4*)(o + 4) = make_float4(v[4], v[5], v[6], v[7]);
-      }
-      const int kvh = (lane - 16) >> 3;
-      bf16_t* vd; int T;
-      if (lat) { T = 1280; vd = p.vt_lat + ((size_t)((l * 8 + ((m - 8192) >> 10)) * 2 + kvh) * 64 + d0) * 1280 + 256 + pos; }
-      else { T = 256; vd = p.vt_ctx + ((size_t)((m >> 8) * 2 + kvh) * 64 + d0) * 256 + pos; }
-#pragma unroll
-      for (int j = 0; j < 8; ++j) vd[(size_t)j * T] = u.h[j];
-    } else {
-#pragma unroll
-      for (int j = 0; j < 4; ++j) u.w[j] = pack2(gelu_t(v[2 * j]), gelu_t(v[2 * j + 1]));
-      *(uint4*)(zr + col) = u.u;
-    }
-  }
-  {
-    const int col = 1280 + lane * 8;
-    U8 u; u.u = c3;
-    float v[8]; float s = 0.f;
-#pragma unroll
-    for (int j = 0; j < 8; ++j) { v[j] = gelu_t(bf2f(u.h[j])); s += v[j]; }
-#pragma unroll
-    for (int o = 1; o <= 16; o <<= 1) s += __shfl_xor(s, o);
-    const float mean = s * (1.f / 256.f);
-    float s2 = 0.f;
-#pragma unroll
-    for (int j = 0; j < 8; ++j) { float d = v[j] - mean; s2 += d * d; }
-#pragma unroll
-    for (int o = 1; o <= 16; o <<= 1) s2 += __shfl_xor(s2, o);
-    if (lane >= 32) {
-      const float rstd = rsqrtf(s2 * (1.f / 256.f) + 1e-6f);
-      const int ch = (lane - 32) * 8;
-#pragma unroll
-      for (int j = 0; j < 8; ++j) v[j] = (v[j] - mean) * rstd * p.mlp_g[l * 256 + ch + j] + p.mlp_b[l * 256 + ch + j];
-    }
+    for (int j = 0; j < 8; ++j) v[j] = v[j] * rinv * p.k_g[l * 64 + d0 + j];
+    if (!lat) {
+      float* o = p.out + OFF_YK + ((((size_t)(m >> 8)) * 2 + l) * 256 + pos) * 128 + lane * 8;
+      *(float4*)o = make_float4(v[0], v[1], v[2], v[3]); *(float4*)(o + 4) = make_float4(v[4], v[5], v[6], v[7]);
+    } else rope8(v, d0, prow, pcol, p.rope);
 #pragma unroll
     for (int j = 0; j < 4; ++j) u.w[j] = pack2(v[2 * j], v[2 * j + 1]);
-    *(uint4*)(zr + col) = u.u;
+    const int kvh = lane >> 3;
+    bf16_t* kd = lat ? p.kb_lat + ((size_t)((l * 8 + ((m - 8192) >> 10)) * 2 + kvh) * 1280 + 256 + pos) * 64 + d0
+                     : p.kb_ctx + ((size_t)((m >> 8) * 2 + kvh) * 256 + pos) * 64 + d0;
+    *(uint4*)kd = u.u;
+  } else if (lane < 32) {
+    if (!lat) {
+      float* o = p.out + OFF_YV + ((((size_t)(m >> 8)) * 2 + l) * 256 + pos) * 128 + (lane - 16) * 8;
+      *(float4*)o = make_float4(v[0], v[1], v[2], v[3]); *(float4*)(o + 4) = make_float4(v[4], v[5], v[6], v[7]);
+    }
+    const int kvh = (lane - 16) >> 3;
+    bf16_t* vd; int T;
+    if (lat) { T = 1280; vd = p.vt_lat + ((size_t)((l * 8 + ((m - 8192) >> 10)) * 2 + kvh) * 64 + d0) * 1280 + 256 + pos; }
+    else { T = 256; vd = p.vt_ctx + ((size_t)((m >> 8) * 2 + kvh) * 64 + d0) * 256 + pos; }
+#pragma unroll
+    for (int j = 0; j < 8; ++j) vd[(size_t)j * T] = u.h[j];
+  } else {
+    const float rstd = rsqrtf(s2 * (1.f / 256.f) + 1e-6f);
+    const int ch = (lane - 32) * 8;
+#pragma unroll
+    for (int j = 0; j < 8; ++j) gl[j] = (gl[j] - mean) * rstd * p.mlp_g[l * 256 + ch + j] + p.mlp_b[l * 256 + ch + j];
+#pragma unroll
+    for (int j = 0; j < 4; ++j) u.w[j] = pack2(gl[2 * j], gl[2 * j + 1]);
+    *(uint4*)(zr + 1536 + ch) = u.u;
   }
 }
 
@@ -647,6 +665,7 @@
 
 DEV void attn_item(const Params& p, int l, int it, char* sm) {
   const int tid = threadIdx.x, lane = tid & 63, w = tid >> 6, q = lane >> 4, c15 = lane & 15;
+  const int qg = w >> 1, kh = w & 1;
   int h, ms, nkt, T; const bf16_t* Kg; const bf16_t* Vg;
   if (it < 512) {
     const int b = it >> 6, qb = it & 7; h = (it >> 3) & 7; ms = 8192 + b * 1024 + qb * 128; nkt = 10; T = 1280;
@@ -668,70 +687,104 @@
     *(uint2*)(Vs_ + vd0 * 136 + vpos) = make_uint2(rv0.x, rv0.y); *(uint2*)(Vs_ + vd0 * 136 + vpos + 8) = make_uint2(rv0.z, rv0.w); \
     *(uint2*)(Vs_ + (vd0 + 32) * 136 + vpos) = make_uint2(rv1.x, rv1.y); *(uint2*)(Vs_ + (vd0 + 32) * 136 + vpos + 8) = make_uint2(rv1.z, rv1.w); } while (0)
   ATT_LOAD(0);
-  const int mq = ms + w * 16;
-  bf16x8 qf[2];
-#pragma unroll
-  for (int s = 0; s < 2; ++s) qf[s] = *(const bf16x8*)(p.zf + (size_t)(mq + c15) * 1792 + h * 64 + s * 32 + q * 8);
+  const int mq = ms + qg * 32;
+  bf16x8 qf[2][2];
+#pragma unroll
+  for (int t = 0; t < 2; ++t)
+#pragma unroll
+    for (int s = 0; s < 2; ++s) qf[t][s] = *(const bf16x8*)(p.zf + (size_t)(mq + t * 16 + c15) * 1792 + h * 64 + s * 32 + q * 8);
   ATT_STORE(0);
   if (nkt > 1) ATT_LOAD(1);
-  __syncthreads();
-  f32x4 o[4];
-  float mrow = -1e30f, lrow = 0.f;
-#pragma unroll
-  for (int j = 0; j < 4; ++j) o[j] = f32x4{0.f, 0.f, 0.f, 0.f};
+#pragma unroll
+  for (int t = 0; t < 2; ++t) {
+    float f[2][8]; float ss = 0.f;
+#pragma unroll
+    for (int s = 0; s < 2; ++s)
+#pragma unroll
+      for (int j = 0; j < 8; ++j) { f[s][j] = bf2f((bf16_t)qf[t][s][j]); ss += f[s][j] * f[s][j]; }
+    ss += __shfl_xor(ss, 16); ss += __shfl_xor(ss, 32);
+    const float rinv = rsqrtf(ss * (1.f / 64.f) + 1e-6f);
+    const int mrow_ = mq + t * 16 + c15;
+    const int pos = (mrow_ - 8192) & 1023;
+#pragma unroll
+    for (int s = 0; s < 2; ++s) {
+      const int dd = s * 32 + q * 8;
+#pragma unroll
+      for (int j = 0; j < 8; ++j) f[s][j] = f[s][j] * rinv * p.q_g[l * 64 + dd + j];
+      if (it < 512) rope8(f[s], dd, pos >> 6, pos & 63, p.rope);
+      U8 pk;
+#pragma unroll
+      for (int j = 0; j < 4; ++j) pk.w[j] = pack2(f[s][2 * j] * QSCALE, f[s][2 * j + 1] * QSCALE);
+      qf[t][s] = pk.v;
+    }
+  }
+  __syncthreads();
+  f32x4 o[2][4];
+  float mrow[2], lrow[2];
+#pragma unroll
+  for (int t = 0; t < 2; ++t) { mrow[t] = -1e30f; lrow[t] = 0.f;
+#pragma unroll
+    for (int j = 0; j < 4; ++j) o[t][j] = f32x4{0.f, 0.f, 0.f, 0.f}; }
   for (int kt = 0; kt < nkt; ++kt) {
     const int cur = kt & 1;
-    const bf16_t* Ks = (const bf16_t*)(sm + cur * 36864);
-    const bf16_t* Vs = Ks + 9216;
-    f32x4 s4[8];
+    const bf16_t* Ks = (const bf16_t*)(sm + cur * 36864) + kh * 64 * 72;
+    const bf16_t* Vs = (const bf16_t*)(sm + cur * 36864) + 9216 + kh * 64;
+    f32x4 s4[2][4];
     {
-      bf16x8 kf[8][2];
-#pragma unroll
-      for (int jn = 0; jn < 8; ++jn)
+      bf16x8 kf[4][2];
+#pragma unroll
+      for (int jn = 0; jn < 4; ++jn)
 #pragma unroll
         for (int s = 0; s < 2; ++s) kf[jn][s] = *(const bf16x8*)(Ks + (jn * 16 + c15) * 72 + s * 32 + q * 8);
       __builtin_amdgcn_sched_barrier(0);
 #pragma unroll
-      for (int jn = 0; jn < 8; ++jn) s4[jn] = mfma16(kf[jn][0], qf[0], f32x4{0.f, 0.f, 0.f, 0.f});
-#pragma unroll
-      for (int jn = 0; jn < 8; ++jn) s4[jn] = mfma16(kf[jn][1], qf[1], s4[jn]);
+      for (int jn = 0; jn < 4; ++jn)
+#pragma unroll
+        for (int t = 0; t < 2; ++t) s4[t][jn] = mfma16(kf[jn][0], qf[t][0], f32x4{0.f, 0.f, 0.f, 0.f});
+#pragma unroll
+      for (int jn = 0; jn < 4; ++jn)
+#pragma unroll
+        for (int t = 0; t < 2; ++t) s4[t][jn] = mfma16(kf[jn][1], qf[t][1], s4[t][jn]);
       __builtin_amdgcn_sched_barrier(0);
     }
-    U8 vf[4][4];
+    U8 vf[4][2];
 #pragma unroll
     for (int jn = 0; jn < 4; ++jn)
 #pragma unroll
-      for (int ks = 0; ks < 4; ++ks) {
-        vf[jn][ks].u = *(const uint4*)(Vs + (jn * 16 + c15) * 136 + ks * 32 + q * 8);
+      for (int ks = 0; ks < 2; ++ks) vf[jn][ks].u = *(const uint4*)(Vs + (jn * 16 + c15) * 136 + ks * 32 + q * 8);
+    __builtin_amdgcn_sched_barrier(0);
+    U8 pb[2][2];
+#pragma unroll
+    for (int t = 0; t < 2; ++t) {
+      float mx = s4[t][0][0];
+#pragma unroll
+      for (int jn = 0; jn < 4; ++jn)
+#pragma unroll
+        for (int r = 0; r < 4; ++r) mx = fmaxf(mx, s4[t][jn][r]);
+      mx = fmaxf(mx, __shfl_xor(mx, 16)); mx = fmaxf(mx, __shfl_xor(mx, 32));
+      const float mnew = fmaxf(mrow[t], mx);
+      const float alpha = __builtin_amdgcn_exp2f(mrow[t] - mnew);
+      mrow[t] = mnew;
+      float ls = 0.f;
+#pragma unroll
+      for (int jn = 0; jn < 4; ++jn)
+#pragma unroll
+        for (int r = 0; r < 4; ++r) { const float pv = __builtin_amdgcn_exp2f(s4[t][jn][r] - mnew); s4[t][jn][r] = pv; ls += pv; }
+      lrow[t] = lrow[t] * alpha + ls;
+#pragma unroll
+      for (int jn = 0; jn < 4; ++jn) { o[t][jn][0] *= alpha; o[t][jn][1] *= alpha; o[t][jn][2] *= alpha; o[t][jn][3] *= alpha; }
+#pragma unroll
+      for (int ks = 0; ks < 2; ++ks) {
+        pb[t][ks].w[0] = pack2(s4[t][2 * ks][0], s4[t][2 * ks][1]); pb[t][ks].w[1] = pack2(s4[t][2 * ks][2], s4[t][2 * ks][3]);
+        pb[t][ks].w[2] = pack2(s4[t][2 * ks + 1][0], s4[t][2 * ks + 1][1]); pb[t][ks].w[3] = pack2(s4[t][2 * ks + 1][2], s4[t][2 * ks + 1][3]);
       }
-    __builtin_amdgcn_sched_barrier(0);
-    float mx = s4[0][0];
-#pragma unroll
-    for (int jn = 0; jn < 8; ++jn)
-#pragma unroll
-      for (int r = 0; r < 4; ++r) mx = fmaxf(mx, s4[jn][r]);
-    mx = fmaxf(mx, __shfl_xor(mx, 16)); mx = fmaxf(mx, __shfl_xor(mx, 32));
-    const float mnew = fmaxf(mrow, mx);
-    const float alpha = __builtin_amdgcn_exp2f(mrow - mnew);
-    mrow = mnew;
-    float ls = 0.f;
-#pragma unroll
-    for (int jn = 0; jn < 8; ++jn)
-#pragma unroll
-      for (int r = 0; r < 4; ++r) { const float pv = __builtin_amdgcn_exp2f(s4[jn][r] - mnew); s4[jn][r] = pv; ls += pv; }
-    lrow = lrow * alpha + ls;
-#pragma unroll
-    for (int jn = 0; jn < 4; ++jn) { o[jn][0] *= alpha; o[jn][1] *= alpha; o[jn][2] *= alpha; o[jn][3] *= alpha; }
-    U8 pb[4];
-#pragma unroll
-    for (int ks = 0; ks < 4; ++ks) {
-      pb[ks].w[0] = pack2(s4[2 * ks][0], s4[2 * ks][1]); pb[ks].w[1] = pack2(s4[2 * ks][2], s4[2 * ks][3]);
-      pb[ks].w[2] = pack2(s4[2 * ks + 1][0], s4[2 * ks + 1][1]); pb[ks].w[3] = pack2(s4[2 * ks + 1][2], s4[2 * ks + 1][3]);
-    }
-#pragma unroll
-    for (int ks = 0; ks < 4; ++ks)
-#pragma unroll
-      for (int jn = 0; jn < 4; ++jn) o[jn] = mfma16(vf[jn][ks].v, pb[ks].v, o[jn]);
+    }
+#pragma unroll
+    for (int ks = 0; ks < 2; ++ks)
+#pragma unroll
+      for (int jn = 0; jn < 4; ++jn)
+#pragma unroll
+        for (int t = 0; t < 2; ++t) o[t][jn] = mfma16(vf[jn][ks].v, pb[t][ks].v, o[t][jn]);
     if (kt + 1 < nkt) {
       ATT_STORE(cur ^ 1);
       if (kt + 2 < nkt) ATT_LOAD(kt + 2);
@@ -740,15 +793,40 @@
   }
 #undef ATT_LOAD
 #undef ATT_STORE
-  float lt = lrow;
-  lt += __shfl_xor(lt, 16); lt += __shfl_xor(lt, 32);
-  const float inv = 1.f / lt;
-  bf16_t* orow = p.abuf + (size_t)(mq + c15) * 1024 + h * 64 + q * 4;
-#pragma unroll
-  for (int jn = 0; jn < 4; ++jn) {
-    uint2 ov; ov.x = pack2(o[jn][0] * inv, o[jn][1] * inv); ov.y = pack2(o[jn][2] * inv, o[jn][3] * inv);
-    *(uint2*)(orow + jn * 16) = ov;
-  }
+  float* mrg = (float*)(sm + 73728) + (size_t)(qg * 64 + lane) * 37;
+  float lt[2];
+#pragma unroll
+  for (int t = 0; t < 2; ++t) { float a = lrow[t]; a += __shfl_xor(a, 16); a += __shfl_xor(a, 32); lt[t] = a; }
+  if (kh == 1) {
+#pragma unroll
+    for (int t = 0; t < 2; ++t) {
+      mrg[t * 18 + 0] = mrow[t]; mrg[t * 18 + 1] = lt[t];
+#pragma unroll
+      for (int jn = 0; jn < 4; ++jn)
+#pragma unroll
+        for (int r = 0; r < 4; ++r) mrg[t * 18 + 2 + jn * 4 + r] = o[t][jn][r];
+    }
+  }
+  __syncthreads();
+  if (kh == 0) {
+#pragma unroll
+    for (int t = 0; t < 2; ++t) {
+      const float m1 = mrg[t * 18 + 0], l1 = mrg[t * 18 + 1];
+      const float mm = fmaxf(mrow[t], m1);
+      const float a0 = __builtin_amdgcn_exp2f(mrow[t] - mm), a1 = __builtin_amdgcn_exp2f(m1 - mm);
+      const float inv = 1.f / (a0 * lt[t] + a1 * l1);
+      const float c0 = a0 * inv, c1 = a1 * inv;
+      bf16_t* orow = p.abuf + (size_t)(mq + t * 16 + c15) * 1024 + h * 64 + q * 4;
+#pragma unroll
+      for (int jn = 0; jn < 4; ++jn) {
+        const float x0 = c0 * o[t][jn][0] + c1 * mrg[t * 18 + 2 + jn * 4 + 0], x1 = c0 * o[t][jn][1] + c1 * mrg[t * 18 + 2 + jn * 4 + 1];
+        const float x2 = c0 * o[t][jn][2] + c1 * mrg[t * 18 + 2 + jn * 4 + 2], x3 = c0 * o[t][jn][3] + c1 * mrg[t * 18 + 2 + jn * 4 + 3];
+        uint2 ov; ov.x = pack2(x0, x1); ov.y = pack2(x2, x3);
+        *(uint2*)(orow + jn * 16) = ov;
+      }
+    }
+  }
+  __syncthreads();
 }
 
 DEV void gmlp_item(const Params& p, int l, int it, char* smem) {
@@ -803,7 +881,7 @@
     for (int mt = 0; mt < 4; ++mt) {
       const int c = mt * 16 + q * 4;
       const uint2 uu = *(const uint2*)(p.zf + m * 1792 + 1280 + g * 64 + c);
-      const float u0 = __uint_as_float(uu.x << 16), u1 = __uint_as_float(uu.x & 0xffff0000u), u2 = __uint_as_float(uu.y << 16), u3 = __uint_as_float(uu.y & 0xffff0000u);
+      const float u0 = gelu_t(__uint_as_float(uu.x << 16)), u1 = gelu_t(__uint_as_float(uu.x & 0xffff0000u)), u2 = gelu_t(__uint_as_float(uu.y << 16)), u3 = gelu_t(__uint_as_float(uu.y & 0xffff0000u));
       uint2 o; o.x = pack2(u0 * (acc[mt][nt][0] + bsv), u1 * (acc[mt][nt][1] + bsv)); o.y = pack2(u2 * (acc[mt][nt][2] + bsv), u3 * (acc[mt][nt][3] + bsv));
       *(uint2*)(p.abuf + m * 1024 + 768 + g * 64 + c) = o;
     }
@@ -851,7 +929,7 @@
     const size_t m = m0 + t;
     const float hf = PCf[m * 256 + C] * cf + HLf[m * 256 + C];
     const float hb = PCb[m * 256 + C] * cb + HLb[m * 256 + C];
-    const float g = bf2f(p.zf[m * 1792 + 1024 + C]);
+    const float g = gelu_t(bf2f(p.zf[m * 1792 + 1024 + C]));
     p.abuf[m * 1024 + 512 + C] = f2bf((hf + hb) * g);
     if (t == 0) hb_first = hb;
     if (t == 63) hf_last = hf;
@@ -875,14 +953,14 @@
   for (int it = VBID; it < 1024; it += VNB) lru_gate_item(p, l, it, smem);
   const int lane = threadIdx.x & 63, mstride = gridDim.x * 8;
   int m = blockIdx.x * 8 + (threadIdx.x >> 6);
-  const int c2off = lane < 32 ? 512 + lane * 8 : 1024 + (lane - 32) * 8;
-  uint4 n1, n2, n3;
-  { const bf16_t* zr = p.zf + (size_t)m * 1792; n1 = *(const uint4*)(zr + lane * 8); n2 = *(const uint4*)(zr + c2off); n3 = *(const uint4*)(zr + 1280 + lane * 8); }
+  const int coff = lane < 32 ? 512 + lane * 8 : 1536 + (lane - 32) * 8;
+  uint4 n1 = *(const uint4*)(p.zf + (size_t)m * 1792 + coff);
+  uint4 n2 = *(const uint4*)(p.zf + (size_t)((m + mstride < MT) ? m + mstride : m) * 1792 + coff);
   for (; m < MT; m += mstride) {
-    const uint4 c1 = n1, c2 = n2, c3 = n3;
-    const int mn = (m + mstride < MT) ? m + mstride : m;
-    { const bf16_t* zr = p.zf + (size_t)mn * 1792; n1 = *(const uint4*)(zr + lane * 8); n2 = *(const uint4*)(zr + c2off); n3 = *(const uint4*)(zr + 1280 + lane * 8); }
-    prep_token_row(p, l, m, lane, c1, c2, c3);
+    const uint4 c = n1; n1 = n2;
+    const int mn = (m + 2 * mstride < MT) ? m + 2 * mstride : m;
+    n2 = *(const uint4*)(p.zf + (size_t)mn * 1792 + coff);
+    prep_token_row(p, l, m, lane, c);
   }
 }
 
```

After: 1.370 ms. About the same (-1.6%).
